# Kernel optimization log

Hardware: AMD Instinct MI355X
Metric: run time of the kernel (lower is better)

The kernel has to match this reference:

```python
"""Two layers of a hybrid autoregressive decoder trunk.

Layer i uses token mixer (i mod 2): layer 0 is a causal multi-scale pooling mixer
(PoolFormer style), layer 1 is MoBA block-sparse attention with learned top-k block
choice and a T5 relative-position bias. Every mixer is followed by a dense squared-ReLU
MLP. Every sub-layer is pre-RMSNorm, adaLN-modulated (shift, scale, gate) by a
per-sequence conditioning vector c, and added to the residual stream. A final RMSNorm
is applied at the end.

Inputs:  x (BATCH, SEQ, D_MODEL) float32, c (BATCH, D_MODEL) float32, plus parameters.
Output:  (BATCH, SEQ, D_MODEL).
"""
import math
import jax, jax.numpy as jnp
from jax import lax

D_MODEL = 1024
BATCH = 4
SEQ = 8192
DEPTH = 2

N_MIXERS = 2
N_POOL_LAYERS = (DEPTH + 1) // 2
N_MOBA_LAYERS = DEPTH // 2
POOL_WINDOWS = (2, 4, 8, 16)
N_POOL_GROUPS = len(POOL_WINDOWS)
POOL_GROUP = D_MODEL // N_POOL_GROUPS
HEAD_DIM = 64
N_HEADS = D_MODEL // HEAD_DIM
MOBA_BLOCK = 256
MOBA_TOPK = 3
Q_CHUNK = 128
NUM_BUCKETS = 32
MAX_DISTANCE = 1024
D_FF = 4 * D_MODEL
EPS = 1e-6


def rmsnorm(x, g):
    xf = x.astype(jnp.float32)
    y = xf * lax.rsqrt(jnp.mean(xf * xf, axis=-1, keepdims=True) + EPS)
    return (y * g.astype(jnp.float32)).astype(x.dtype)


def modulate(h, shift, scale):
    return h * (1 + scale[:, None, :]) + shift[:, None, :]


def t5_bucket(dist):
    """Causal (unidirectional) T5 bucket of a non-negative int32 distance."""
    max_exact = NUM_BUCKETS // 2
    nf = jnp.maximum(dist, 1).astype(jnp.float32)
    large = max_exact + (jnp.log(nf / max_exact) / math.log(MAX_DISTANCE / max_exact)
                         * (NUM_BUCKETS - max_exact)).astype(jnp.int32)
    large = jnp.minimum(large, NUM_BUCKETS - 1)
    return jnp.where(dist < max_exact, dist, large)


def pool_mixer(h, w_pool, pool_scale):
    """Causal multi-scale pooling: per channel group g, trailing mean over POOL_WINDOWS[g]
    positions (count excludes positions before the sequence start) minus the token,
    then a per-group linear map and a per-channel scale."""
    B, S, D = h.shape
    hf = h.astype(jnp.float32)
    cs = jnp.concatenate([jnp.zeros((B, 1, D), jnp.float32), jnp.cumsum(hf, axis=1)], axis=1)
    t = jnp.arange(S)
    groups = []
    for g, w in enumerate(POOL_WINDOWS):
        sl = slice(g * POOL_GROUP, (g + 1) * POOL_GROUP)
        cs_g = cs[:, :, sl]
        lo = jnp.maximum(t + 1 - w, 0)
        win_sum = cs_g[:, 1:] - jnp.take(cs_g, lo, axis=1)
        cnt = jnp.minimum(t + 1, w).astype(jnp.float32)[None, :, None]
        groups.append(win_sum / cnt - hf[:, :, sl])
    pooled = jnp.stack(groups, axis=2)
    y = jnp.einsum('bsgi,gio->bsgo', pooled, w_pool.astype(jnp.float32)).reshape(B, S, D)
    return (y * pool_scale.astype(jnp.float32)).astype(h.dtype)


def moba_attention(h, w_qkv, w_o, rel_bias):
    """MoBA: per head, each query scores every fully-past key block by q . mean(k_block),
    keeps the top min(3, #past blocks) plus its own block (causal inside), and attends
    over the gathered blocks' keys/values with a T5 relative-position bias."""
    B, S, D = h.shape
    H, Dh, BL = N_HEADS, HEAD_DIM, MOBA_BLOCK
    qkv = h @ w_qkv
    q, k, v = jnp.split(qkv, 3, axis=-1)
    q = q.reshape(B, S, H, Dh).transpose(0, 2, 1, 3)
    k = k.reshape(B, S, H, Dh).transpose(0, 2, 1, 3)
    v = v.reshape(B, S, H, Dh).transpose(0, 2, 1, 3)
    nb = -(-S // BL)
    pad = nb * BL - S
    kb = jnp.pad(k, ((0, 0), (0, 0), (0, pad), (0, 0))).reshape(B, H, nb, BL, Dh)
    vb = jnp.pad(v, ((0, 0), (0, 0), (0, pad), (0, 0))).reshape(B, H, nb, BL, Dh)
    kmean = jnp.mean(kb.astype(jnp.float32), axis=3)
    top = min(MOBA_TOPK, nb - 1)
    scale = HEAD_DIM ** -0.5
    rb = rel_bias.astype(jnp.float32)
    rbT = rb.T
    bi = jnp.arange(B)[:, None, None]
    hi = jnp.arange(H)[None, :, None]
    hi4 = jnp.arange(H)[None, :, None, None]
    n_chunks = S // Q_CHUNK

    def chunk_fn(ci):
        s0 = ci * Q_CHUNK
        qf = lax.dynamic_slice_in_dim(q, s0, Q_CHUNK, axis=2).astype(jnp.float32)
        tq = s0 + jnp.arange(Q_CHUNK)
        own = s0 // BL
        k_own = lax.dynamic_index_in_dim(kb, own, axis=2, keepdims=False)
        v_own = lax.dynamic_index_in_dim(vb, own, axis=2, keepdims=False)
        dist_own = tq[:, None] - (own * BL + jnp.arange(BL))[None, :]
        bias_own = rb[t5_bucket(jnp.maximum(dist_own, 0))].transpose(2, 0, 1)[None]
        logit_own = jnp.einsum('bhqd,bhkd->bhqk', qf, k_own.astype(jnp.float32)) * scale + bias_own
        logit_own = jnp.where((dist_own >= 0)[None, None], logit_own, -jnp.inf)
        logits = []
        sel = []
        if top > 0:
            gate = jnp.einsum('bhqd,bhnd->bhqn', qf, kmean)
            past = jnp.arange(nb) < own
            gate = jnp.where(past[None, None, None], gate, -jnp.inf)
            _, idx = lax.top_k(gate, top)
            for r in range(top):
                idx_r = idx[..., r]
                k_sel = kb[bi, hi, idx_r]
                kpos = idx_r[..., None] * BL + jnp.arange(BL)
                dist = tq[None, None, :, None] - kpos
                bias_r = rbT[hi4, t5_bucket(jnp.maximum(dist, 0))]
                lg = jnp.einsum('bhqd,bhqkd->bhqk', qf, k_sel.astype(jnp.float32)) * scale + bias_r
                lg = jnp.where((idx_r < own)[..., None], lg, -jnp.inf)
                logits.append(lg)
                sel.append(idx_r)
        logits.append(logit_own)
        p = jax.nn.softmax(jnp.concatenate(logits, axis=-1), axis=-1)
        out = jnp.einsum('bhqk,bhkd->bhqd', p[..., top * BL:], v_own.astype(jnp.float32))
        for r in range(top):
            v_sel = vb[bi, hi, sel[r]]
            out = out + jnp.einsum('bhqk,bhqkd->bhqd', p[..., r * BL:(r + 1) * BL],
                                   v_sel.astype(jnp.float32))
        return out.astype(h.dtype)

    o = lax.map(chunk_fn, jnp.arange(n_chunks))
    o = o.transpose(1, 0, 3, 2, 4).reshape(B, S, D)
    return o @ w_o


def squared_relu_mlp(h, w_up, w_down):
    a = jax.nn.relu(h @ w_up)
    return (a * a) @ w_down


def setup_inputs(seed: int = 0) -> dict:
    key = jax.random.key(seed)
    ks = jax.random.split(key, 16)
    f32 = jnp.float32
    D = D_MODEL
    nrm = lambda k, shape, s: jax.random.normal(k, shape, f32) * s
    return {
        "x": nrm(ks[0], (BATCH, SEQ, D), 1.0),
        "c": nrm(ks[1], (BATCH, D), 1.0),
        "rel_bias": nrm(ks[2], (NUM_BUCKETS, N_HEADS), 0.5),
        "w_mod": nrm(ks[3], (DEPTH, D, 6 * D), 0.5 * D ** -0.5),
        "b_mod": nrm(ks[4], (DEPTH, 6 * D), 0.02),
        "norm_mix": 1.0 + nrm(ks[5], (DEPTH, D), 0.02),
        "norm_mlp": 1.0 + nrm(ks[6], (DEPTH, D), 0.02),
        "w_pool": nrm(ks[7], (N_POOL_LAYERS, N_POOL_GROUPS, POOL_GROUP, POOL_GROUP), POOL_GROUP ** -0.5),
        "pool_scale": 1.0 + nrm(ks[8], (N_POOL_LAYERS, D), 0.05),
        "w_qkv": nrm(ks[9], (N_MOBA_LAYERS, D, 3 * D), D ** -0.5),
        "w_o": nrm(ks[10], (N_MOBA_LAYERS, D, D), D ** -0.5),
        "w_up": nrm(ks[11], (DEPTH, D, D_FF), D ** -0.5),
        "w_down": nrm(ks[12], (DEPTH, D_FF, D), D_FF ** -0.5),
        "norm_final": 1.0 + nrm(ks[13], (D,), 0.02),
    }


def reference(x, c, rel_bias, w_mod, b_mod, norm_mix, norm_mlp, w_pool, pool_scale,
              w_qkv, w_o, w_up, w_down, norm_final):
    c_act = jax.nn.silu(c)
    for i in range(DEPTH):
        mod = c_act @ w_mod[i] + b_mod[i]
        sh1, sc1, g1, sh2, sc2, g2 = jnp.split(mod, 6, axis=-1)
        h = modulate(rmsnorm(x, norm_mix[i]), sh1, sc1)
        if i % N_MIXERS == 0:
            y = pool_mixer(h, w_pool[i // N_MIXERS], pool_scale[i // N_MIXERS])
        else:
            y = moba_attention(h, w_qkv[i // N_MIXERS], w_o[i // N_MIXERS], rel_bias)
        x = x + g1[:, None, :] * y
        h = modulate(rmsnorm(x, norm_mlp[i]), sh2, sc2)
        x = x + g2[:, None, :] * squared_relu_mlp(h, w_up[i], w_down[i])
    return rmsnorm(x, norm_final)
```

## Files before the change

kernel.hip:

```cpp
#include <hip/hip_runtime.h>
#include <utility>
#include <cstdio>
#include <cstdint>

__device__ __forceinline__ float shx(float v, int m, int lane) { return __builtin_bit_cast(float, __builtin_amdgcn_ds_bpermute((lane ^ m) << 2, __builtin_bit_cast(int, v))); }
__device__ __forceinline__ unsigned shup(unsigned v, int o, int lane) { return (unsigned)__builtin_amdgcn_ds_bpermute(((lane - o) & 63) << 2, (int)v); }
__device__ __forceinline__ size_t hm_off(size_t row, int b, int h) { return (row + (size_t)(15 * b + h) * 8192) * 64; }
__device__ __forceinline__ int lane_id() { unsigned z = 0u; asm volatile("" : "+s"(z)); return (int)__builtin_amdgcn_mbcnt_hi(~0u, __builtin_amdgcn_mbcnt_lo(~0u, z)); }

namespace pg8 {
#define PG8_LAS __attribute__((address_space(3)))
#define PG8_GAS __attribute__((address_space(1)))
typedef unsigned short bf16_t;
typedef short bf16x8 __attribute__((ext_vector_type(8)));
typedef float f32x4 __attribute__((ext_vector_type(4)));
typedef unsigned u32x4 __attribute__((ext_vector_type(4)));
constexpr int BM = 256, BK = 64, HALF = 128, HTB = HALF * BK * 2, STAGE_BYTES = 8 * HTB, NXCD = 8, WGM = 8;

__host__ __device__ __forceinline__ int lds_byte(int r, int c) { const int st = (r >> 4) * 2 + (c >> 5), rr = r & 15, cc = c & 31, ob = rr * 64 + cc * 2; return st * 1024 + (ob ^ (((ob >> 9) & 1) << 5)); }
__host__ __device__ __forceinline__ void stage_rc(int b, int& R, int& C) { const int st = b / 1024, sb = b % 1024, swz = sb ^ (((sb >> 9) & 1) << 5); R = (st >> 1) * 16 + swz / 64; C = (st & 1) * 32 + (swz % 64) / 2; }
__host__ __device__ __forceinline__ int perm32(int rho) { const int n = rho >> 4, i = rho & 15; return 8 * (i >> 2) + 4 * n + (i & 3); }

struct Unit { int pm, pn; };
struct Gemm { const PG8_GAS bf16_t* A; const PG8_GAS bf16_t* Bt; int M, N, K, lda, a_pn_off, a_tileb; size_t b_bstride = 0; };

struct StaticOrder {
    int nM, nN, nwg, G, c;
    __host__ __device__ void init(int M, int N, int G_, int c_) { nM = M / BM; nN = N / BM; nwg = nM * nN; G = G_; c = c_; }
    __host__ __device__ bool next(int i, Unit& u) const {
        const long L = (long)i * G + c; if (L >= nwg) return false;
        int wgid = (int)L; { const int q = nwg / NXCD, r = nwg % NXCD, xcd = wgid % NXCD, off = wgid / NXCD; wgid = (xcd < r ? xcd * (q + 1) : r * (q + 1) + (xcd - r) * q) + off; }
        const int nig = WGM * nN, gid = wgid / nig, fm = gid * WGM, gsz = (nM - fm) < WGM ? (nM - fm) : WGM;
        u.pm = fm + ((wgid % nig) % gsz); u.pn = (wgid % nig) / gsz; return true;
    }
};

__device__ __forceinline__ unsigned cvt_pk_bf16(float lo, float hi) { unsigned r; asm volatile("v_cvt_pk_bf16_f32 %0, %1, %2" : "=v"(r) : "v"(lo), "v"(hi)); return r; }

constexpr int SEQ_ = 8192;
constexpr float EPS_ = 1e-6f;
constexpr float C2_ = 0.125f * 1.4426950408889634f;


__device__ __forceinline__ float row_rstd(const PG8_GAS float* SS, int row, int fq, int fr) {
    const f32x4 s4 = *(const PG8_GAS f32x4*)(SS + (size_t)row * 16 + 4 * fq);
    float s = (s4[0] + s4[1]) + (s4[2] + s4[3]);
    const int ln = fq * 16 + fr; s += shx(s, 16, ln); s += shx(s, 32, ln);
    return rsqrtf(s * (1.0f / 1024.0f) + EPS_);
}

constexpr int RSTD_TAB_OFF = 132096;
__device__ __forceinline__ void fill_rstd_tab(PG8_LAS unsigned char* ldsbase, int par, const PG8_GAS float* SS, int pm, int wid, int lane) {
    if (lane < 32) { const int r = wid * 32 + lane; const PG8_GAS f32x4* p = (const PG8_GAS f32x4*)(SS + (size_t)(pm * BM + r) * 16);
        const f32x4 a = p[0], b = p[1], c = p[2], d = p[3];
        const float g0 = (a[0] + a[1]) + (a[2] + a[3]), g1 = (b[0] + b[1]) + (b[2] + b[3]), g2 = (c[0] + c[1]) + (c[2] + c[3]), g3 = (d[0] + d[1]) + (d[2] + d[3]);
        ((PG8_LAS float*)(ldsbase + RSTD_TAB_OFF + par * 1024))[r] = rsqrtf(((g0 + g1) + (g2 + g3)) * (1.0f / 1024.0f) + EPS_); }
}
__device__ __forceinline__ f32x4 bf_lo4(const u32x4& w) { return (f32x4){__builtin_bit_cast(float, w.x << 16), __builtin_bit_cast(float, w.x & 0xffff0000u), __builtin_bit_cast(float, w.y << 16), __builtin_bit_cast(float, w.y & 0xffff0000u)}; }
__device__ __forceinline__ f32x4 bf_hi4(const u32x4& w) { return (f32x4){__builtin_bit_cast(float, w.z << 16), __builtin_bit_cast(float, w.z & 0xffff0000u), __builtin_bit_cast(float, w.w << 16), __builtin_bit_cast(float, w.w & 0xffff0000u)}; }
struct EpiRes {
    static constexpr bool PERM = true, NEEDS_RSTD = false;
    const PG8_GAS bf16_t* Rb; PG8_GAS bf16_t* Xb; const PG8_GAS float* gate; const PG8_GAS float* cscale; PG8_GAS float* SS;
    __device__ __forceinline__ void operator()(f32x4 (&acc)[2][2][4][2], const Unit& u, int wr, int wc, int fr, int fq) const {
        const int b = u.pm >> 5, colb = u.pn * BM + wc * 32 + 8 * fq, row0 = u.pm * BM + wr * 64 + fr;
        float ssq[2][4];
#pragma unroll
        for (int bj = 0; bj < 2; ++bj) {
            f32x4 gt[2];
#pragma unroll
            for (int n = 0; n < 2; ++n) { const int col = colb + bj * HALF + 4 * n;
                f32x4 gv = *(const PG8_GAS f32x4*)(gate + b * 6144 + col); if (cscale) gv = gv * *(const PG8_GAS f32x4*)(cscale + col); gt[n] = gv; }
#pragma unroll
            for (int ai = 0; ai < 2; ++ai)
#pragma unroll
                for (int m = 0; m < 4; ++m) { const size_t off = ((size_t)(u.pm * 4 + u.pn) * 256 + (wr * 64 + fr + ai * HALF + m * 16)) * 256 + (wc * 32 + 8 * fq + bj * HALF);
                    const u32x4 rw = *(const PG8_GAS u32x4*)(Rb + off); const f32x4 r0 = bf_lo4(rw), r1 = bf_hi4(rw);
                    const f32x4 y0 = r0 + gt[0] * acc[ai][bj][m][0], y1 = r1 + gt[1] * acc[ai][bj][m][1];
                    u32x4 xw; xw.x = cvt_pk_bf16(y0[0], y0[1]); xw.y = cvt_pk_bf16(y0[2], y0[3]); xw.z = cvt_pk_bf16(y1[0], y1[1]); xw.w = cvt_pk_bf16(y1[2], y1[3]);
                    *(PG8_GAS u32x4*)(Xb + off) = xw;
                    const f32x4 x0 = bf_lo4(xw), x1 = bf_hi4(xw);
                    const float q = (x0[0] * x0[0] + x0[1] * x0[1]) + (x0[2] * x0[2] + x0[3] * x0[3]) + (x1[0] * x1[0] + x1[1] * x1[1]) + (x1[2] * x1[2] + x1[3] * x1[3]);
                    ssq[ai][m] = (bj == 0) ? q : ssq[ai][m] + q;
                }
        }
#pragma unroll
        for (int ai = 0; ai < 2; ++ai)
#pragma unroll
            for (int m = 0; m < 4; ++m) { float q = ssq[ai][m]; q += shx(q, 16, fq * 16 + fr); q += shx(q, 32, fq * 16 + fr); if (fq == 0) SS[(size_t)(row0 + ai * HALF + m * 16) * 16 + u.pn * 4 + wc] = q; }
    }
};

struct EpiFinal {
    static constexpr bool PERM = true, NEEDS_RSTD = false;
    const PG8_GAS bf16_t* R; PG8_GAS float* OUT; const PG8_GAS float* gate; const PG8_GAS float* gfin; PG8_GAS float* SS; PG8_GAS unsigned* cnt;
    __device__ __forceinline__ void operator()(f32x4 (&acc)[2][2][4][2], const Unit& u, int wr, int wc, int fr_, int fq_) const {
        int fr = fr_, fq = fq_; asm volatile("" : "+v"(fr), "+v"(fq));
        const int b = u.pm >> 5, colb = u.pn * BM + wc * 32 + 8 * fq, row0 = u.pm * BM + wr * 64 + fr, ln = fq * 16 + fr;
        float ssq[2][4];
#pragma unroll
        for (int bj = 0; bj < 2; ++bj) {
            const f32x4 gt0 = *(const PG8_GAS f32x4*)(gate + b * 6144 + colb + bj * HALF), gt1 = *(const PG8_GAS f32x4*)(gate + b * 6144 + colb + bj * HALF + 4);
#pragma unroll
            for (int ai = 0; ai < 2; ++ai)
#pragma unroll
                for (int m = 0; m < 4; ++m) { const size_t off = (size_t)(row0 + ai * HALF + m * 16) * 1024 + colb + bj * HALF;
                    const u32x4 rw = *(const PG8_GAS u32x4*)(R + ((size_t)(u.pm * 4 + u.pn) * 256 + (wr * 64 + fr + ai * HALF + m * 16)) * 256 + (wc * 32 + 8 * fq + bj * HALF));
                    const f32x4 x0 = bf_lo4(rw) + gt0 * acc[ai][bj][m][0], x1 = bf_hi4(rw) + gt1 * acc[ai][bj][m][1];
                    acc[ai][bj][m][0] = x0; acc[ai][bj][m][1] = x1;
                    const float q = (x0[0] * x0[0] + x0[1] * x0[1]) + (x0[2] * x0[2] + x0[3] * x0[3]) + (x1[0] * x1[0] + x1[1] * x1[1]) + (x1[2] * x1[2] + x1[3] * x1[3]);
                    ssq[ai][m] = (bj == 0) ? q : ssq[ai][m] + q;
                    asm volatile("" : "+v"(acc[ai][bj][m][0]), "+v"(acc[ai][bj][m][1]), "+v"(ssq[ai][m]));
                    if (m & 1) asm volatile("" ::: "memory"); }
        }
#pragma unroll
        for (int ai = 0; ai < 2; ++ai)
#pragma unroll
            for (int m = 0; m < 4; ++m) { float q = ssq[ai][m]; q += shx(q, 16, ln); q += shx(q, 32, ln);
                if (fq == 0) __hip_atomic_store(SS + (size_t)(row0 + ai * HALF + m * 16) * 16 + u.pn * 4 + wc, q, __ATOMIC_RELAXED, __HIP_MEMORY_SCOPE_AGENT); }
        asm volatile("s_waitcnt vmcnt(0)" ::: "memory");
        PG8_GAS unsigned* c = cnt + 64 * u.pm;
        if (ln == 0) (void)__hip_atomic_fetch_add(c, 1u, __ATOMIC_RELAXED, __HIP_MEMORY_SCOPE_AGENT);
        for (unsigned sp = 0; sp < (1u << 22); ++sp) { if ((unsigned)__builtin_amdgcn_readfirstlane((int)__hip_atomic_load(c, __ATOMIC_RELAXED, __HIP_MEMORY_SCOPE_AGENT)) >= 32u) break; __builtin_amdgcn_s_sleep(2); }
        int row1 = row0, colc = colb; asm volatile("" : "+v"(row1), "+v"(colc));
        float rs[2][4];
#pragma unroll
        for (int ai = 0; ai < 2; ++ai)
#pragma unroll
            for (int m = 0; m < 4; ++m) { const PG8_GAS float* sp4 = SS + (size_t)(row1 + ai * HALF + m * 16) * 16 + 4 * fq;
                float t = (__hip_atomic_load(sp4, __ATOMIC_RELAXED, __HIP_MEMORY_SCOPE_AGENT) + __hip_atomic_load(sp4 + 1, __ATOMIC_RELAXED, __HIP_MEMORY_SCOPE_AGENT))
                        + (__hip_atomic_load(sp4 + 2, __ATOMIC_RELAXED, __HIP_MEMORY_SCOPE_AGENT) + __hip_atomic_load(sp4 + 3, __ATOMIC_RELAXED, __HIP_MEMORY_SCOPE_AGENT));
                t += shx(t, 16, ln); t += shx(t, 32, ln); rs[ai][m] = rsqrtf(t * (1.0f / 1024.0f) + EPS_); }
#pragma unroll
        for (int bj = 0; bj < 2; ++bj) {
            const f32x4 g0 = *(const PG8_GAS f32x4*)(gfin + colc + bj * HALF), g1 = *(const PG8_GAS f32x4*)(gfin + colc + bj * HALF + 4);
#pragma unroll
            for (int ai = 0; ai < 2; ++ai)
#pragma unroll
                for (int m = 0; m < 4; ++m) { const size_t off = (size_t)(row1 + ai * HALF + m * 16) * 1024 + colc + bj * HALF;
                    *(PG8_GAS f32x4*)(OUT + off) = acc[ai][bj][m][0] * rs[ai][m] * g0; *(PG8_GAS f32x4*)(OUT + off + 4) = acc[ai][bj][m][1] * rs[ai][m] * g1; }
        }
    }
};

struct EpiUp {
    static constexpr bool PERM = true;
    static constexpr bool NEEDS_RSTD = true;
    const PG8_GAS float* SS; const PG8_GAS float* bias; PG8_GAS bf16_t* O; int ldc; PG8_LAS unsigned char* ldsb; int par;
    __device__ __forceinline__ void operator()(f32x4 (&acc)[2][2][4][2], const Unit& u, int wr, int wc, int fr, int fq) const {
        const int b = u.pm >> 5, colb = u.pn * BM + wc * 32 + 8 * fq, row0 = u.pm * BM + wr * 64 + fr;
        float rs[2][4];
#pragma unroll
        for (int ai = 0; ai < 2; ++ai)
#pragma unroll
            for (int m = 0; m < 4; ++m) rs[ai][m] = ((const PG8_LAS float*)(ldsb + RSTD_TAB_OFF + par * 1024))[wr * 64 + fr + ai * HALF + m * 16];
#pragma unroll
        for (int bj = 0; bj < 2; ++bj) {
            const f32x4 bv0 = *(const PG8_GAS f32x4*)(bias + (size_t)b * ldc + colb + bj * HALF), bv1 = *(const PG8_GAS f32x4*)(bias + (size_t)b * ldc + colb + bj * HALF + 4);
#pragma unroll
            for (int ai = 0; ai < 2; ++ai)
#pragma unroll
                for (int m = 0; m < 4; ++m) { f32x4 v0 = acc[ai][bj][m][0] * rs[ai][m] + bv0, v1 = acc[ai][bj][m][1] * rs[ai][m] + bv1;
#pragma unroll
                    for (int j = 0; j < 4; ++j) { v0[j] = fmaxf(v0[j], 0.f); v1[j] = fmaxf(v1[j], 0.f); }
                    v0 = v0 * v0; v1 = v1 * v1;
                    u32x4 w; w.x = cvt_pk_bf16(v0[0], v0[1]); w.y = cvt_pk_bf16(v0[2], v0[3]); w.z = cvt_pk_bf16(v1[0], v1[1]); w.w = cvt_pk_bf16(v1[2], v1[3]);
                    *(PG8_GAS u32x4*)(O + ((size_t)(u.pm * 16 + u.pn) * 256 + (wr * 64 + fr + ai * HALF + m * 16)) * 256 + (wc * 32 + 8 * fq + bj * HALF)) = w; }
        }
    }
};

struct EpiQKV {
    static constexpr bool PERM = true;
    static constexpr bool NEEDS_RSTD = true;
    const PG8_GAS float* SS; const PG8_GAS float* bias; PG8_GAS bf16_t* Q; size_t split_stride; PG8_GAS float* KMP; PG8_LAS unsigned char* ldsb; int par;
    __device__ __forceinline__ void operator()(f32x4 (&acc)[2][2][4][2], const Unit& u, int wr, int wc, int fr, int fq) const {
        const int b = u.pm >> 5, t = u.pn >> 2, colt = (u.pn & 3) * BM + wc * 32 + 8 * fq, colb = u.pn * BM + wc * 32 + 8 * fq, row0 = u.pm * BM + wr * 64 + fr;
        PG8_GAS bf16_t* base = Q + (size_t)t * split_stride; const float sc = (t == 0) ? C2_ : 1.0f;
        float rs[2][4];
#pragma unroll
        for (int ai = 0; ai < 2; ++ai)
#pragma unroll
            for (int m = 0; m < 4; ++m) rs[ai][m] = ((const PG8_LAS float*)(ldsb + RSTD_TAB_OFF + par * 1024))[wr * 64 + fr + ai * HALF + m * 16];
#pragma unroll
        for (int bj = 0; bj < 2; ++bj) {
            const f32x4 bv0 = *(const PG8_GAS f32x4*)(bias + (size_t)b * 3072 + colb + bj * HALF), bv1 = *(const PG8_GAS f32x4*)(bias + (size_t)b * 3072 + colb + bj * HALF + 4);
            f32x4 cs0 = {0.f, 0.f, 0.f, 0.f}, cs1 = cs0;
#pragma unroll
            for (int ai = 0; ai < 2; ++ai)
#pragma unroll
                for (int m = 0; m < 4; ++m) { f32x4 v0 = acc[ai][bj][m][0] * rs[ai][m] + bv0, v1 = acc[ai][bj][m][1] * rs[ai][m] + bv1;
                    cs0 += v0; cs1 += v1; v0 = v0 * sc; v1 = v1 * sc;
                    u32x4 w; w.x = cvt_pk_bf16(v0[0], v0[1]); w.y = cvt_pk_bf16(v0[2], v0[3]); w.z = cvt_pk_bf16(v1[0], v1[1]); w.w = cvt_pk_bf16(v1[2], v1[3]);
                    *(PG8_GAS u32x4*)(base + hm_off((size_t)(row0 + ai * HALF + m * 16), b, (colt + bj * HALF) >> 6) + ((colt + bj * HALF) & 63)) = w; }
            if (t == 1) {
#pragma unroll
                for (int o = 1; o < 16; o <<= 1) {
#pragma unroll
                    for (int j = 0; j < 4; ++j) { cs0[j] += shx(cs0[j], o, fq * 16 + fr); cs1[j] += shx(cs1[j], o, fq * 16 + fr); } }
                if (fr == 0) { PG8_GAS float* kp = KMP + ((size_t)u.pm * 2 + wr) * 1024 + colt + bj * HALF; *(f32x4*)kp = cs0; *(PG8_GAS f32x4*)(kp + 4) = cs1; }
            }
        }
    }
};

template <class Epi, class Sched, bool ALIGN_EPI>
__device__ __forceinline__ void gemm_phase(PG8_LAS unsigned char* lds, const Gemm g, const Sched& S, const Epi& E_, int wave_id) {
    Epi E = E_;
    int tid = wave_id * 64 + lane_id(); asm volatile("" : "+v"(tid));
    const int wid = __builtin_amdgcn_readfirstlane(tid >> 6), lane = tid & 63, wr = wid >> 2, wc = wid & 3, fr = lane & 15, fq = lane >> 4;
    const int K = g.K, nt = K / BK, lda = g.lda;
    unsigned voffA[2], voffB[2];
#pragma unroll
    for (int i = 0; i < 2; ++i) { int R, C; stage_rc(tid * 16 + i * 8192, R, C); const int Rb = Epi::PERM ? ((R & ~31) + perm32(R & 31)) : R;
        voffA[i] = (unsigned)(R * lda + C) * 2u; voffB[i] = (unsigned)(Rb * K + C) * 2u; }
    const size_t kstep = (size_t)(BK * 2);
    const size_t hstepA = (size_t)HALF * lda * 2, tstepA = (g.a_tileb == 512) ? 2 * hstepA : (size_t)(K / 256) * g.a_tileb, hstepB = (size_t)HALF * K * 2, tstepB = 2 * hstepB;
    const size_t tileb = (size_t)g.a_tileb;
#define PG8_KOFF(t) ((size_t)((t) >> 2) * tileb + (size_t)((t) & 3) * 128)
    const unsigned ldsw = (unsigned)wid * 1024u;
    const int aoff = lds_byte(wr * 64 + fr, fq * 8), boff = lds_byte(wc * 32 + fr, fq * 8);
#define PG8_SA(b, h) (((b) * 2 + (h)) * HTB)
#define PG8_SB(b, h) ((4 + (b) * 2 + (h)) * HTB)
#define PG8_STAGE(bufoff, gbase, voff) do { _Pragma("unroll") for (int _i = 0; _i < 2; ++_i) \
        __builtin_amdgcn_global_load_lds((const PG8_GAS unsigned*)((const PG8_GAS char*)(gbase) + (voff)[_i]), (PG8_LAS unsigned*)(lds + (bufoff) + ldsw + _i * 8192), 16, 0, 0); } while (0)
#define PG8_LDA(dst, b, h) do { _Pragma("unroll") for (int m = 0; m < 4; ++m) _Pragma("unroll") for (int k = 0; k < 2; ++k) dst[m][k] = *(const PG8_LAS bf16x8*)(lds + PG8_SA(b, h) + aoff + m * 2048 + k * 1024); } while (0)
#define PG8_LDB(dst, b, h) do { _Pragma("unroll") for (int n = 0; n < 2; ++n) _Pragma("unroll") for (int k = 0; k < 2; ++k) dst[n][k] = *(const PG8_LAS bf16x8*)(lds + PG8_SB(b, h) + boff + n * 2048 + k * 1024); } while (0)
#define PG8_MMA(ai, bj, At, Bt) do { __builtin_amdgcn_s_setprio(1); _Pragma("unroll") for (int m = 0; m < 4; ++m) _Pragma("unroll") for (int n = 0; n < 2; ++n) _Pragma("unroll") for (int k = 0; k < 2; ++k) \
        acc[ai][bj][m][n] = __builtin_amdgcn_mfma_f32_16x16x32_bf16(Bt[n][k], At[m][k], acc[ai][bj][m][n], 0, 0, 0); __builtin_amdgcn_s_setprio(0); } while (0)
#define PG8_WAIT_V(n) asm volatile("s_waitcnt vmcnt(" #n ")" ::: "memory")
#define PG8_WAIT_L(n) asm volatile("s_waitcnt lgkmcnt(" #n ")" ::: "memory")
#define PG8_BAR __builtin_amdgcn_s_barrier()
#define PG8_SCHED __builtin_amdgcn_sched_barrier(0)
    Unit cur, nxt; int ui = 0;
    if (!S.next(0, cur)) return;
    int rpar = 0;
    if constexpr (Epi::NEEDS_RSTD) { fill_rstd_tab(lds, 0, E.SS, cur.pm, wid, lane); E.par = 0; }
    f32x4 acc[2][2][4][2];
#pragma unroll
    for (int a = 0; a < 2; ++a)
#pragma unroll
        for (int b = 0; b < 2; ++b)
#pragma unroll
            for (int m = 0; m < 4; ++m)
#pragma unroll
                for (int n = 0; n < 2; ++n) acc[a][b][m][n] = (f32x4){0.f, 0.f, 0.f, 0.f};
    bf16x8 At[4][2], B0[2][2], B1[2][2];
    const PG8_GAS char* cA = (const PG8_GAS char*)g.A + (size_t)cur.pm * tstepA + (size_t)cur.pn * g.a_pn_off * 2; const PG8_GAS char* cB = (const PG8_GAS char*)g.Bt + (size_t)cur.pn * tstepB + (size_t)(cur.pm >> 5) * g.b_bstride;
    PG8_STAGE(PG8_SB(0, 0), cB, voffB); PG8_STAGE(PG8_SB(0, 1), cB + hstepB, voffB); PG8_STAGE(PG8_SA(0, 0), cA, voffA); PG8_STAGE(PG8_SA(0, 1), cA + hstepA, voffA);
    if (wr == 1) PG8_BAR;
    PG8_WAIT_V(2); PG8_BAR;
    PG8_STAGE(PG8_SB(1, 0), cB + kstep, voffB); PG8_STAGE(PG8_SA(1, 0), cA + kstep, voffA); PG8_STAGE(PG8_SB(1, 1), cB + hstepB + kstep, voffB);
    PG8_WAIT_V(6); PG8_BAR;
    for (;;) {
        const bool has_next = S.next(ui + 1, nxt);
        const PG8_GAS char* nA = has_next ? (const PG8_GAS char*)g.A + (size_t)nxt.pm * tstepA + (size_t)nxt.pn * g.a_pn_off * 2 : cA; const PG8_GAS char* nB = has_next ? (const PG8_GAS char*)g.Bt + (size_t)nxt.pn * tstepB + (size_t)(nxt.pm >> 5) * g.b_bstride : cB;
        for (int t = 0; t < nt; t += 2) {
            const bool last = (t == nt - 2);
            const PG8_GAS char* a1 = cA + PG8_KOFF(t + 1);
            const PG8_GAS char* a2 = last ? nA : cA + PG8_KOFF(t + 2); const PG8_GAS char* b2 = last ? nB : cB + (size_t)(t + 2) * kstep;
            const PG8_GAS char* a3 = a2 + kstep; const PG8_GAS char* b3 = b2 + kstep;
            PG8_LDB(B0, 0, 0); PG8_LDB(B1, 0, 1); PG8_SCHED; PG8_LDA(At, 0, 0); PG8_STAGE(PG8_SA(1, 1), a1 + hstepA, voffA);
            PG8_WAIT_V(8); PG8_WAIT_L(0); PG8_BAR; PG8_MMA(0, 0, At, B0); PG8_MMA(0, 1, At, B1); PG8_BAR; PG8_SCHED;
            PG8_LDA(At, 0, 1); PG8_STAGE(PG8_SB(0, 0), b2, voffB); PG8_STAGE(PG8_SB(0, 1), b2 + hstepB, voffB); PG8_STAGE(PG8_SA(0, 0), a2, voffA);
            PG8_WAIT_V(8); PG8_WAIT_L(0); PG8_BAR; PG8_MMA(1, 0, At, B0); PG8_MMA(1, 1, At, B1); PG8_BAR; PG8_SCHED;
            PG8_LDB(B0, 1, 0); PG8_LDB(B1, 1, 1); PG8_SCHED; PG8_LDA(At, 1, 0); PG8_STAGE(PG8_SA(0, 1), a2 + hstepA, voffA);
            PG8_WAIT_V(8); PG8_WAIT_L(0); PG8_BAR; PG8_MMA(0, 0, At, B0); PG8_MMA(0, 1, At, B1); PG8_BAR; PG8_SCHED;
            PG8_LDA(At, 1, 1); PG8_STAGE(PG8_SB(1, 0), b3, voffB); PG8_STAGE(PG8_SB(1, 1), b3 + hstepB, voffB); PG8_STAGE(PG8_SA(1, 0), a3, voffA);
            PG8_WAIT_V(8); PG8_WAIT_L(0); PG8_BAR; PG8_MMA(1, 0, At, B0); PG8_MMA(1, 1, At, B1); PG8_BAR; PG8_SCHED;
        }
        if constexpr (ALIGN_EPI) { if (wr == 0) PG8_BAR; }
        if constexpr (Epi::NEEDS_RSTD) E.par = rpar;
        E(acc, cur, wr, wc, fr, fq);
        if constexpr (Epi::NEEDS_RSTD) { if (has_next && nxt.pm != cur.pm) { rpar ^= 1; fill_rstd_tab(lds, rpar, E.SS, nxt.pm, wid, lane); } }
        if (!has_next) break;
#pragma unroll
        for (int a = 0; a < 2; ++a)
#pragma unroll
            for (int b = 0; b < 2; ++b)
#pragma unroll
                for (int m = 0; m < 4; ++m)
#pragma unroll
                    for (int n = 0; n < 2; ++n) acc[a][b][m][n] = (f32x4){0.f, 0.f, 0.f, 0.f};
        cur = nxt; cA = nA; cB = nB; ++ui;
        if constexpr (ALIGN_EPI) { if (wr == 1) PG8_BAR; }
    }
    PG8_WAIT_V(0);
    if constexpr (!ALIGN_EPI) { if (wr == 0) PG8_BAR; }
    PG8_BAR;
#undef PG8_KOFF
#undef PG8_SA
#undef PG8_SB
#undef PG8_STAGE
#undef PG8_LDA
#undef PG8_LDB
#undef PG8_MMA
#undef PG8_WAIT_V
#undef PG8_WAIT_L
#undef PG8_BAR
#undef PG8_SCHED
}
}

constexpr int NWAVES = 8;
constexpr int BATCH = 4, SEQ = 8192, D = 1024, NH = 16, HD = 64, FF = 4096, M = BATCH * SEQ, NQKV = 3 * D, NBLK = 32, BLK = 256;
constexpr float EPS = 1e-6f;
constexpr float LOG2E = 1.4426950408889634f;

constexpr size_t MiB = 1u << 20;
constexpr size_t WS_CTL = 0, CTL_ZERO_BYTES = 1 * MiB;
constexpr size_t WS_MOD = 1 * MiB;
constexpr size_t WS_BIAS_UP0 = WS_MOD + 256 * 1024;
constexpr size_t WS_BIAS_QKV = WS_BIAS_UP0 + 64 * 1024;
constexpr size_t WS_BIAS_UP1 = WS_BIAS_QKV + 64 * 1024;
constexpr size_t WS_KMP = 2 * MiB;
constexpr size_t WS_SS = 3 * MiB;
constexpr size_t WS_WPOOL = 6 * MiB, WS_WQKV = 8 * MiB, WS_WO = 14 * MiB, WS_WUP0 = 16 * MiB, WS_WUP1 = 24 * MiB, WS_WDN0 = 32 * MiB, WS_WDN1 = 40 * MiB;
constexpr size_t WS_XNA = 48 * MiB, WS_XNB = 112 * MiB;
constexpr size_t WS_WSUP0 = 112 * MiB, WS_WSUP1 = 144 * MiB;
constexpr size_t OUT_WSQKV = 96 * MiB;
constexpr size_t WS_HB = 176 * MiB;
constexpr size_t WS_Q = 176 * MiB, WS_K = 240 * MiB, WS_V = 304 * MiB;
constexpr size_t WS_PL = 496 * MiB;
constexpr size_t WS_CNT = 503 * MiB;
constexpr size_t WS_KBM = 503 * MiB + 512 * 1024;
constexpr size_t WS_POB = 48 * MiB;
constexpr size_t WS_SEG = 368 * MiB;
constexpr size_t WS_XR = 432 * MiB;
constexpr size_t WS_O = 368 * MiB;
constexpr size_t WS_DUMP = 504 * MiB;
constexpr size_t WS_END = 506 * MiB;
constexpr int CW_BAR = 4096;
constexpr int CW_FIN = 24576;
constexpr int CW_TOT = 16384;

constexpr int RING_OFF = 0, RING_BYTES = 131072;
constexpr int LDSCTL_OFF = RING_BYTES, MISC_OFF = LDSCTL_OFF + 320;
constexpr int LDS_BYTES = 151552;

#define GAS __attribute__((address_space(1)))
#define LAS __attribute__((address_space(3)))
typedef unsigned short bf16;
typedef unsigned v4u __attribute__((ext_vector_type(4)));
typedef unsigned v2u __attribute__((ext_vector_type(2)));
typedef float f32x4 __attribute__((ext_vector_type(4)));
typedef GAS unsigned gu32;
#define RLX_AGENT __ATOMIC_RELAXED, __HIP_MEMORY_SCOPE_AGENT
#define LDS_WAIT() asm volatile("s_waitcnt lgkmcnt(0)" ::: "memory")
__device__ __forceinline__ unsigned f2bf(float f) { unsigned u = __builtin_bit_cast(unsigned, f); return (u + 0x7fffu + ((u >> 16) & 1u)) >> 16; }
__device__ __forceinline__ unsigned pk2(float lo, float hi) { return f2bf(lo) | (f2bf(hi) << 16); }
__device__ __forceinline__ float bf2f(unsigned short v) { return __builtin_bit_cast(float, (unsigned)v << 16); }

#define XB_TMO      128
#define XB_XCNT(j)  (256  + 64 * (j))
#define XB_XSUB(j)  (1280 + 64 * (j))
#define XB_XGEN(j)  (2304 + 64 * (j))
#define XB_TOP      3328
#define XB_TOPGEN   3392
#define XCD_BAR_WORDS 3456
#define XB_SPIN_CAP (1u << 18)
__device__ __forceinline__ unsigned xb_ld(GAS unsigned* p)              { return __hip_atomic_load(p, __ATOMIC_RELAXED, __HIP_MEMORY_SCOPE_AGENT); }
__device__ __forceinline__ unsigned xb_add(GAS unsigned* p, unsigned v) { return __hip_atomic_fetch_add(p, v, __ATOMIC_RELAXED, __HIP_MEMORY_SCOPE_AGENT); }
__device__ __forceinline__ unsigned xb_xcc_id() { return (unsigned)__builtin_amdgcn_s_getreg((3 << 11) | 20) & 0xFu; }
#define XB_SPIN(cond, bar) do { unsigned _sp = 0; while (cond) { __builtin_amdgcn_s_sleep(1); \
    if ((++_sp & 255u) == 0u) { if (xb_ld(&(bar)[XB_TMO])) break; if (_sp > XB_SPIN_CAP) { (void)xb_add(&(bar)[XB_TMO], 1u); break; } } } } while (0)
struct XcdBarrier { GAS unsigned* bar; unsigned x; volatile LAS unsigned* st; int wave; };
__device__ __forceinline__ XcdBarrier xcd_barrier_post(GAS unsigned* bar, volatile LAS unsigned* st) {
    XcdBarrier b; b.bar = bar; b.x = xb_xcc_id(); b.st = st;
    if (threadIdx.x == 0) (void)xb_add(&bar[XB_XCNT(b.x)], 1u);
    return b;
}
__device__ __forceinline__ void xcd_barrier_complete(GAS unsigned* bar, unsigned x, unsigned& nloc, unsigned& nx) {
    const unsigned G = gridDim.x * gridDim.y * gridDim.z;
    unsigned sum, cnt, mine, sp = 0u;
    for (;;) {
        sum = 0u; cnt = 0u; mine = 0u;
#pragma unroll
        for (unsigned j = 0; j < 16; ++j) { const unsigned c = xb_ld(&bar[XB_XCNT(j)]); sum += c; cnt += (c > 0u) ? 1u : 0u; mine = (j == x) ? c : mine; }
        if (sum == G) break;
        __builtin_amdgcn_s_sleep(1);
        if ((++sp & 255u) == 0u) { if (xb_ld(&bar[XB_TMO])) break; if (sp > XB_SPIN_CAP) { (void)xb_add(&bar[XB_TMO], 1u); break; } }
    }
    nloc = mine > 0u ? mine : 1u; nx = cnt > 0u ? cnt : 1u;
}
__device__ __forceinline__ void xcd_barrier(const XcdBarrier& b) {
    asm volatile("s_waitcnt vmcnt(0)" ::: "memory");
    __syncthreads();
    if (b.wave == 0 && lane_id() == 0) {
        GAS unsigned* bar = b.bar; asm volatile("" : "+s"(bar));
        const unsigned bx = xb_xcc_id();
        __builtin_amdgcn_s_waitcnt(0);
        unsigned nloc = b.st[0], nx = b.st[1];
        if (nloc == 0u) { xcd_barrier_complete(bar, bx, nloc, nx); b.st[0] = nloc; b.st[1] = nx; }
        const unsigned old = xb_add(&bar[XB_XSUB(bx)], 1u);
        const unsigned gen = old / nloc;
        if (old + 1u == (gen + 1u) * nloc) {
            __builtin_amdgcn_fence(__ATOMIC_RELEASE, "agent");
            asm volatile("s_waitcnt vmcnt(0)" ::: "memory");
            const unsigned og = xb_add(&bar[XB_TOP], 1u);
            const unsigned tg = og / nx;
            if (og + 1u == (tg + 1u) * nx) xb_add(&bar[XB_TOPGEN], 1u);
            else XB_SPIN(xb_ld(&bar[XB_TOPGEN]) == tg, bar);
            __builtin_amdgcn_fence(__ATOMIC_ACQUIRE, "agent");
            xb_add(&bar[XB_XGEN(bx)], 1u);
            asm volatile("s_waitcnt vmcnt(0)" ::: "memory");
        } else {
            XB_SPIN(xb_ld(&bar[XB_XGEN(bx)]) == gen, bar);
            __builtin_amdgcn_fence(__ATOMIC_ACQUIRE, "agent");
            asm volatile("s_waitcnt vmcnt(0)" ::: "memory");
        }
    }
    __syncthreads();
}

struct Args { const GAS float* in[14]; GAS float* out; GAS unsigned char* ws; };
struct Frame {
    LAS unsigned char* lds; int tid, lane, wave, vcu, G;
    const GAS float *x, *c, *rel_bias, *w_mod, *b_mod, *norm_mix, *norm_mlp, *w_pool, *pool_scale, *w_qkv, *w_o, *w_up, *w_down, *norm_final;
    GAS float* out; GAS unsigned char* ws;
};
__device__ __forceinline__ float wave_sum(float v) {
#pragma unroll
    for (int o = 1; o < 64; o <<= 1) v += __shfl_xor(v, o);
    return v;
}

struct TItem { const GAS float* W; GAS bf16* WT; int K, N, row_off, item; };
__device__ __forceinline__ void tload(const TItem& I, f32x4 (&t)[8], int lane) {
    const int nblk = I.N / 32, kb = I.item / nblk, nb = I.item % nblk, k0 = 64 * kb, n0 = 32 * nb;
#pragma unroll
    for (int i = 0; i < 8; ++i) t[i] = *(const GAS f32x4*)(I.W + (size_t)(k0 + 8 * i + (lane >> 3)) * I.N + n0 + 4 * (lane & 7));
}
__device__ __forceinline__ void tstore(const TItem& I, const f32x4 (&t)[8], LAS float* scr, int lane) {
    const int nblk = I.N / 32, kb = I.item / nblk, nb = I.item % nblk, k0 = 64 * kb, n0 = 32 * nb;
#pragma unroll
    for (int i = 0; i < 8; ++i) { LAS float* d = scr + (8 * i + (lane >> 3)) * 33 + 4 * (lane & 7); d[0] = t[i][0]; d[1] = t[i][1]; d[2] = t[i][2]; d[3] = t[i][3]; }
    LDS_WAIT(); asm volatile("" ::: "memory");
    const int c = lane & 7;
#pragma unroll
    for (int j = 0; j < 4; ++j) { const int n = (lane >> 3) + 8 * j; const LAS float* s = scr + (8 * c) * 33 + n;
        v4u o; o.x = pk2(s[0 * 33], s[1 * 33]); o.y = pk2(s[2 * 33], s[3 * 33]); o.z = pk2(s[4 * 33], s[5 * 33]); o.w = pk2(s[6 * 33], s[7 * 33]);
        *(GAS v4u*)(I.WT + (size_t)(I.row_off + n0 + n) * I.K + k0 + 8 * c) = o; }
    LDS_WAIT(); asm volatile("" ::: "memory");
}
__device__ __forceinline__ void p0_prologue(Frame& F) {
    if (F.vcu < 192) {
        LAS float* cact = (LAS float*)(F.lds + 67584);
        LAS float* red = (LAS float*)(F.lds + 67584 + 16384);
        const int l = F.vcu / 96, j0 = (F.vcu % 96) * 64;
        for (int i = F.tid; i < 4096; i += NWAVES * 64) { const float v = F.c[i]; cact[i] = v / (1.f + __expf(-v)); }
        __syncthreads();
        const int sub = F.lane >> 4, c4 = F.lane & 15;
        f32x4 a0 = {0.f, 0.f, 0.f, 0.f}, a1 = a0, a2 = a0, a3 = a0;
        const GAS float* wb = F.w_mod + (size_t)l * 1024 * 6144 + j0 + 4 * c4;
#pragma unroll
        for (int it = 0; it < 32; ++it) { const int k = 32 * it + 4 * F.wave + sub; const f32x4 wv = *(const GAS f32x4*)(wb + (size_t)k * 6144);
            a0 += wv * cact[k]; a1 += wv * cact[1024 + k]; a2 += wv * cact[2048 + k]; a3 += wv * cact[3072 + k]; }
#pragma unroll
        for (int j = 0; j < 4; ++j) { a0[j] += __shfl_xor(a0[j], 16); a0[j] += __shfl_xor(a0[j], 32); a1[j] += __shfl_xor(a1[j], 16); a1[j] += __shfl_xor(a1[j], 32);
            a2[j] += __shfl_xor(a2[j], 16); a2[j] += __shfl_xor(a2[j], 32); a3[j] += __shfl_xor(a3[j], 16); a3[j] += __shfl_xor(a3[j], 32); }
        if (sub == 0) { LAS f32x4* r4 = (LAS f32x4*)(red + F.wave * 256); r4[0 * 16 + c4] = a0; r4[1 * 16 + c4] = a1; r4[2 * 16 + c4] = a2; r4[3 * 16 + c4] = a3; }
        __syncthreads();
        if (F.tid < 256) { const int b = F.tid >> 6, col = F.tid & 63; float s = 0.f;
#pragma unroll
            for (int w = 0; w < 8; ++w) s += red[w * 256 + b * 64 + col];
            ((GAS float*)(F.ws + WS_MOD))[(l * 4 + b) * 6144 + j0 + col] = s + F.b_mod[l * 6144 + j0 + col]; }
    }
    LAS float* scr = (LAS float*)(F.lds + RING_OFF + F.wave * 8448);
    const int gw = F.vcu * NWAVES + F.wave, NGW = F.G * NWAVES;
    constexpr int I_POOL = 4 * 32, I_QKV = 16 * 96, I_O = 16 * 32, I_UP = 16 * 128, I_DN = 64 * 32;
    constexpr int NITEMS = I_POOL + I_QKV + I_O + 2 * I_UP + 2 * I_DN;
    auto desc = [&](int it) -> TItem {
        int r = it;
        if (r < I_POOL) { const int g = r / 32; return TItem{F.w_pool + (size_t)g * 65536, (GAS bf16*)(F.ws + WS_WPOOL), 256, 256, g * 256, r % 32}; } r -= I_POOL;
        if (r < I_QKV) return TItem{F.w_qkv, (GAS bf16*)(F.ws + WS_WQKV), D, NQKV, 0, r}; r -= I_QKV;
        if (r < I_O) return TItem{F.w_o, (GAS bf16*)(F.ws + WS_WO), D, D, 0, r}; r -= I_O;
        if (r < 2 * I_UP) { const int l = r / I_UP; return TItem{F.w_up + (size_t)l * D * FF, (GAS bf16*)(F.ws + (l ? WS_WUP1 : WS_WUP0)), D, FF, 0, r % I_UP}; } r -= 2 * I_UP;
        const int l = r / I_DN; return TItem{F.w_down + (size_t)l * FF * D, (GAS bf16*)(F.ws + (l ? WS_WDN1 : WS_WDN0)), FF, D, 0, r % I_DN};
    };
    f32x4 ta[8], tb[8], tc[8], td[8];
    int it = gw;
    if (it < NITEMS) { TItem c0 = desc(it), c1 = c0; bool h1 = it + NGW < NITEMS; tload(c0, ta, F.lane); if (h1) { c1 = desc(it + NGW); tload(c1, tb, F.lane); }
        for (;;) {
            const int i2 = it + 2 * NGW, i3 = it + 3 * NGW; const bool h2 = i2 < NITEMS, h3 = i3 < NITEMS; TItem n0 = c0, n1 = c1;
            if (h2) { n0 = desc(i2); tload(n0, tc, F.lane); }
            if (h3) { n1 = desc(i3); tload(n1, td, F.lane); }
            tstore(c0, ta, scr, F.lane);
            if (h1) tstore(c1, tb, scr, F.lane);
            if (!h2) break;
#pragma unroll
            for (int i = 0; i < 8; ++i) { ta[i] = tc[i]; tb[i] = td[i]; }
            c0 = n0; c1 = n1; h1 = h3; it = i2;
        } }
}

__device__ __forceinline__ void p1_bias(Frame& F) {
    const int gw = F.vcu * NWAVES + F.wave, NGW = F.G * NWAVES;
    const GAS float* MOD = (const GAS float*)(F.ws + WS_MOD);
#pragma unroll 1
    for (int seg = 0; seg < 3; ++seg) {
        const GAS bf16* wt; const GAS float* sh; GAS float* dst; int N; GAS bf16* wsc; const GAS float* gam;
        if (seg == 0) { N = 4096; wt = (const GAS bf16*)(F.ws + WS_WUP0); sh = MOD + 3072; dst = (GAS float*)(F.ws + WS_BIAS_UP0); wsc = (GAS bf16*)(F.ws + WS_WSUP0); gam = F.norm_mlp; }
        else if (seg == 1) { N = 3072; wt = (const GAS bf16*)(F.ws + WS_WQKV); sh = MOD + 4 * 6144; dst = (GAS float*)(F.ws + WS_BIAS_QKV); wsc = (GAS bf16*)((GAS unsigned char*)F.out + OUT_WSQKV); gam = F.norm_mix + D; }
        else { N = 4096; wt = (const GAS bf16*)(F.ws + WS_WUP1); sh = MOD + 4 * 6144 + 3072; dst = (GAS float*)(F.ws + WS_BIAS_UP1); wsc = (GAS bf16*)(F.ws + WS_WSUP1); gam = F.norm_mlp + D; }
        int n = gw; if (n >= N) continue;
        float shv[4][16], gv[4][16];
#pragma unroll
        for (int b = 0; b < 4; ++b) { const GAS f32x4* sp = (const GAS f32x4*)(sh + b * 6144 + F.lane * 16); const GAS f32x4* cp = (const GAS f32x4*)(sh + 1024 + b * 6144 + F.lane * 16); const GAS f32x4* gp = (const GAS f32x4*)(gam + F.lane * 16);
#pragma unroll
            for (int j = 0; j < 4; ++j) { const f32x4 sv = sp[j], cv = cp[j], g4 = gp[j];
#pragma unroll
                for (int i = 0; i < 4; ++i) { shv[b][4 * j + i] = sv[i]; gv[b][4 * j + i] = g4[i] * (1.0f + cv[i]); } } }
        v4u w0 = *(const GAS v4u*)(wt + (size_t)n * 1024 + F.lane * 16), w1 = *(const GAS v4u*)(wt + (size_t)n * 1024 + F.lane * 16 + 8);
        for (;;) {
            const int nn = n + NGW; const bool hn = nn < N; v4u x0 = w0, x1 = w1;
            if (hn) { x0 = *(const GAS v4u*)(wt + (size_t)nn * 1024 + F.lane * 16); x1 = *(const GAS v4u*)(wt + (size_t)nn * 1024 + F.lane * 16 + 8); }
            float wf[16];
#pragma unroll
            for (int j = 0; j < 4; ++j) { wf[2 * j] = __builtin_bit_cast(float, w0[j] << 16); wf[2 * j + 1] = __builtin_bit_cast(float, w0[j] & 0xffff0000u);
                wf[8 + 2 * j] = __builtin_bit_cast(float, w1[j] << 16); wf[8 + 2 * j + 1] = __builtin_bit_cast(float, w1[j] & 0xffff0000u); }
#pragma unroll
            for (int b = 0; b < 4; ++b) { float s = 0.f;
#pragma unroll
                for (int i = 0; i < 16; ++i) s += wf[i] * shv[b][i];
                s = wave_sum(s); if (F.lane == 0) dst[b * N + n] = s;
                unsigned pk[8];
#pragma unroll
                for (int i = 0; i < 8; ++i) pk[i] = pg8::cvt_pk_bf16(wf[2 * i] * gv[b][2 * i], wf[2 * i + 1] * gv[b][2 * i + 1]);
                GAS v4u* wp = (GAS v4u*)(wsc + ((size_t)b * N + n) * 1024 + F.lane * 16); wp[0] = (v4u){pk[0], pk[1], pk[2], pk[3]}; wp[1] = (v4u){pk[4], pk[5], pk[6], pk[7]}; }
            if (!hn) break;
            w0 = x0; w1 = x1; n = nn;
        }
    }
}
__device__ __forceinline__ void p1_pool(Frame& F) {
    LAS float* ring = (LAS float*)(F.lds + RING_OFF);
    const GAS float* MOD = (const GAS float*)(F.ws + WS_MOD); GAS bf16* XN = (GAS bf16*)(F.ws + WS_XNA); GAS bf16* XR = (GAS bf16*)(F.ws + WS_XR);
    for (int run = F.vcu; run < M / 128; run += F.G) {
        const int t0 = run * 128, s0 = t0 % SEQ, b = t0 / SEQ;
        f32x4 gam[4];
#pragma unroll
        for (int j = 0; j < 4; ++j) gam[j] = *(const GAS f32x4*)(F.norm_mix + 4 * (F.lane + 64 * j));
        const int c4 = F.tid & 255, rh = F.tid >> 8, gi = c4 >> 6, w = 2 << gi;
        const f32x4 sc1 = *(const GAS f32x4*)(MOD + b * 6144 + 1024 + 4 * c4) + 1.0f;
        f32x4 v[2][4];
        const GAS float* xb = F.x + (size_t)b * SEQ * D + 4 * F.lane;
        int st = (s0 > 0 ? -1 : 0);
#pragma unroll
        for (int rr = 0; rr < 2; ++rr)
#pragma unroll
            for (int j = 0; j < 4; ++j) v[rr][j] = *(const GAS f32x4*)(xb + (size_t)(s0 + 16 * st + 2 * F.wave + rr) * D + 256 * j);
        for (; st < 8; ++st) {
            if (st >= 0) {
#pragma unroll
                for (int rr = 0; rr < 2; ++rr)
#pragma unroll
                    for (int j = 0; j < 4; ++j) { v2u o2; o2.x = pk2(v[rr][j][0], v[rr][j][1]); o2.y = pk2(v[rr][j][2], v[rr][j][3]);
                        { const size_t trow = (size_t)b * SEQ + s0 + 16 * st + 2 * F.wave + rr; *(GAS v2u*)(XR + (((trow >> 8) * 4 + j) * 256 + (trow & 255)) * 256 + 4 * F.lane) = o2; } } }
            float ss0 = 0.f, ss1 = 0.f;
#pragma unroll
            for (int j = 0; j < 4; ++j) { ss0 += (v[0][j][0] * v[0][j][0] + v[0][j][1] * v[0][j][1]) + (v[0][j][2] * v[0][j][2] + v[0][j][3] * v[0][j][3]);
                ss1 += (v[1][j][0] * v[1][j][0] + v[1][j][1] * v[1][j][1]) + (v[1][j][2] * v[1][j][2] + v[1][j][3] * v[1][j][3]); }
#pragma unroll
            for (int o = 1; o < 64; o <<= 1) { ss0 += __shfl_xor(ss0, o); ss1 += __shfl_xor(ss1, o); }
            const float rs0 = rsqrtf(ss0 * (1.0f / D) + EPS), rs1 = rsqrtf(ss1 * (1.0f / D) + EPS);
            { const int sr = s0 + 16 * st + 2 * F.wave;
#pragma unroll
              for (int j = 0; j < 4; ++j) { *(LAS f32x4*)(ring + (sr & 31) * 1024 + 4 * (F.lane + 64 * j)) = v[0][j] * rs0 * gam[j]; *(LAS f32x4*)(ring + ((sr + 1) & 31) * 1024 + 4 * (F.lane + 64 * j)) = v[1][j] * rs1 * gam[j]; } }
            if (st + 1 < 8) {
#pragma unroll
                for (int rr = 0; rr < 2; ++rr)
#pragma unroll
                    for (int j = 0; j < 4; ++j) v[rr][j] = *(const GAS f32x4*)(xb + (size_t)(s0 + 16 * (st + 1) + 2 * F.wave + rr) * D + 256 * j); }
            __syncthreads();
            if (st >= 0) {
                const int sA = s0 + 16 * st + 8 * rh;
                f32x4 sum = {0.f, 0.f, 0.f, 0.f};
                { const int cnt0 = (sA < w) ? sA : w; for (int i = 1; i <= cnt0; ++i) sum += *(const LAS f32x4*)(ring + ((sA - i) & 31) * 1024 + 4 * c4); }
#pragma unroll
                for (int r = 0; r < 8; ++r) { const int s = sA + r; const f32x4 cur = *(const LAS f32x4*)(ring + (s & 31) * 1024 + 4 * c4);
                    sum += cur; if (s >= w) sum -= *(const LAS f32x4*)(ring + ((s - w) & 31) * 1024 + 4 * c4);
                    const float inv = 1.0f / (float)((s + 1 < w) ? s + 1 : w);
                    const f32x4 p = (sum * inv - cur) * sc1;
                    v2u o; o.x = pk2(p[0], p[1]); o.y = pk2(p[2], p[3]);
                    *(GAS v2u*)(XN + ((size_t)b * SEQ + s) * D + 4 * c4) = o; }
            }
            __syncthreads();
        }
    }
}

__device__ __forceinline__ int t5_bucket(int dist) {
    if (dist < 16) return dist;
    int b = 16;
    b += (dist >= 21); b += (dist >= 27); b += (dist >= 35); b += (dist >= 46); b += (dist >= 59); b += (dist >= 77); b += (dist >= 99); b += (dist >= 128);
    b += (dist >= 166); b += (dist >= 216); b += (dist >= 280); b += (dist >= 363); b += (dist >= 470); b += (dist >= 609); b += (dist >= 790);
    return b;
}
namespace att {
typedef short bf16x8 __attribute__((ext_vector_type(8)));
typedef short s16x4 __attribute__((ext_vector_type(4)));
typedef short v4i16_t __attribute__((ext_vector_type(4)));
typedef float f32x16 __attribute__((ext_vector_type(16)));
typedef float f32x2_t __attribute__((ext_vector_type(2)));
typedef __bf16 bf16x2_t __attribute__((ext_vector_type(2)));
typedef LAS const char* lds_cptr;
constexpr int L_K = 0, L_V = 32768, L_LUT = 132096, L_QI = 141312, L_CUM = 142336, L_PRE = 142592;
constexpr int LUTN = 2304;
__device__ __forceinline__ int crow(int r, int hi) { return (r & 3) + 8 * (r >> 2) + 4 * hi; }
__device__ __forceinline__ unsigned cvtpk(float lo, float hi) { f32x2_t v = {lo, hi}; bf16x2_t b = __builtin_convertvector(v, bf16x2_t); return __builtin_bit_cast(unsigned, b); }
__device__ __forceinline__ s16x4 vtr(lds_cptr p) { return __builtin_bit_cast(s16x4, __builtin_amdgcn_ds_read_tr16_b64_v4i16((LAS v4i16_t*)p)); }
__device__ __forceinline__ float swap_add(float v) { auto rr = __builtin_amdgcn_permlane32_swap(__float_as_uint(v), __float_as_uint(v), false, false); return __uint_as_float(rr[0]) + __uint_as_float(rr[1]); }

__device__ __forceinline__ void load_kv(LAS unsigned char* lds, const GAS bf16* Kb, const GAS bf16* Vb, int b, int h, int n, int w, int lane) {
#pragma unroll
    for (int t = 0; t < 4; ++t) {
        const size_t kr = (size_t)b * SEQ + n * BLK + 64 * t + lane, vr = (size_t)b * SEQ + n * BLK + 64 * t + 16 * (w & 3) + (lane >> 2);
        const v4u kv = *(const GAS v4u*)(Kb + hm_off(kr, b, h) + w * 8);
        const v4u vv = *(const GAS v4u*)(Vb + hm_off(vr, b, h) + (w >> 2) * 32 + (lane & 3) * 8);
        *(LAS v4u*)(lds + L_K + t * 8192 + w * 1024 + lane * 16) = kv;
        *(LAS v4u*)(lds + L_V + t * 8192 + w * 1024 + lane * 16) = vv;
    }
}
__device__ __forceinline__ void build_lut(LAS unsigned char* lds, const GAS float* rel_bias, int h, int tid) {
    for (int i = tid; i < LUTN; i += NWAVES * 64) ((LAS float*)(lds + L_LUT))[i] = (i <= 2047) ? rel_bias[t5_bucket(2047 - i) * NH + h] * LOG2E : 0.f;
}
__device__ __forceinline__ void qk_tile(f32x16& p0, f32x16& p1, lds_cptr Kt, const bf16x8* qr, const f32x16& cinit, int r32, int hi) {
    const unsigned kb0 = (unsigned)(r32 * 128 + ((hi ^ ((r32 >> 1) & 7)) * 16));
#pragma unroll
    for (int d0 = 0; d0 < 4; ++d0) {
        const bf16x8 b0 = *(LAS const bf16x8*)(Kt + (kb0 ^ (unsigned)(d0 * 32))), b1 = *(LAS const bf16x8*)(Kt + (kb0 ^ (unsigned)(d0 * 32)) + 4096);
        if (d0 == 0) { p0 = __builtin_amdgcn_mfma_f32_32x32x16_bf16(b0, qr[0], cinit, 0, 0, 0); p1 = __builtin_amdgcn_mfma_f32_32x32x16_bf16(b1, qr[0], cinit, 0, 0, 0); }
        else { p0 = __builtin_amdgcn_mfma_f32_32x32x16_bf16(b0, qr[d0], p0, 0, 0, 0); p1 = __builtin_amdgcn_mfma_f32_32x32x16_bf16(b1, qr[d0], p1, 0, 0, 0); }
    }
}
template <bool BIAS, bool MASK>
__device__ __forceinline__ void softmax_tile(f32x16& p0, f32x16& p1, LAS const float* lutp, int jt, int qrel, int hi, float& l, v4u* pa) {
#pragma unroll
    for (int r = 0; r < 16; ++r) { const int ko = 64 * jt + (r & 3) + 8 * (r >> 2);
        if (BIAS) { p0[r] += lutp[ko]; p1[r] += lutp[ko + 32]; }
        if (MASK) { const int kv = ko + 4 * hi; if (kv > qrel) p0[r] = -INFINITY; if (kv + 32 > qrel) p1[r] = -INFINITY; }
        p0[r] = __builtin_amdgcn_exp2f(p0[r]); p1[r] = __builtin_amdgcn_exp2f(p1[r]); }
    float s = 0.f;
#pragma unroll
    for (int r = 0; r < 16; ++r) s += p0[r] + p1[r];
    l += s;
    pa[0] = (v4u){cvtpk(p0[0], p0[1]), cvtpk(p0[2], p0[3]), cvtpk(p0[4], p0[5]), cvtpk(p0[6], p0[7])};
    pa[1] = (v4u){cvtpk(p0[8], p0[9]), cvtpk(p0[10], p0[11]), cvtpk(p0[12], p0[13]), cvtpk(p0[14], p0[15])};
    pa[2] = (v4u){cvtpk(p1[0], p1[1]), cvtpk(p1[2], p1[3]), cvtpk(p1[4], p1[5]), cvtpk(p1[6], p1[7])};
    pa[3] = (v4u){cvtpk(p1[8], p1[9]), cvtpk(p1[10], p1[11]), cvtpk(p1[12], p1[13]), cvtpk(p1[14], p1[15])};
}
__device__ __forceinline__ void pv_tile(f32x16* o, lds_cptr Vt, unsigned vo0, const v4u* pa) {
#pragma unroll
    for (int d0 = 0; d0 < 2; ++d0)
#pragma unroll
        for (int ks = 0; ks < 4; ++ks) { const s16x4 lo = vtr(Vt + (vo0 ^ (unsigned)(d0 * 64)) + ks * 2048), hi = vtr(Vt + (vo0 ^ (unsigned)(d0 * 64)) + ks * 2048 + 1024);
            const bf16x8 vf = (bf16x8){lo[0], lo[1], lo[2], lo[3], hi[0], hi[1], hi[2], hi[3]};
            o[d0] = __builtin_amdgcn_mfma_f32_32x32x16_bf16(vf, __builtin_bit_cast(bf16x8, pa[ks]), o[d0], 0, 0, 0); }
}
__device__ __forceinline__ void qk_half(f32x16& p, lds_cptr Kt, int s, const bf16x8* qr, const f32x16& cinit, int r32, int hi) {
    lds_cptr kb = Kt + hi * 1024 + r32 * 16 + s * 512;
#pragma unroll
    for (int d0 = 0; d0 < 4; ++d0) { const bf16x8 b0 = *(LAS const bf16x8*)(kb + d0 * 2048);
        if (d0 == 0) p = __builtin_amdgcn_mfma_f32_32x32x16_bf16(b0, qr[0], cinit, 0, 0, 0); else p = __builtin_amdgcn_mfma_f32_32x32x16_bf16(b0, qr[d0], p, 0, 0, 0); }
}
template <bool BIAS>
__device__ __forceinline__ void softmax_half(f32x16& p, LAS const float* lutp, int jt, int s, float& l, v4u& pa0, v4u& pa1) {
#pragma unroll
    for (int r = 0; r < 16; ++r) { const int ko = 64 * jt + 32 * s + (r & 3) + 8 * (r >> 2);
        if (BIAS) p[r] += lutp[ko];
        p[r] = __builtin_amdgcn_exp2f(p[r]); }
    float sm = 0.f;
#pragma unroll
    for (int r = 0; r < 16; ++r) sm += p[r];
    l += sm;
    pa0 = (v4u){cvtpk(p[0], p[1]), cvtpk(p[2], p[3]), cvtpk(p[4], p[5]), cvtpk(p[6], p[7])};
    pa1 = (v4u){cvtpk(p[8], p[9]), cvtpk(p[10], p[11]), cvtpk(p[12], p[13]), cvtpk(p[14], p[15])};
}
__device__ __forceinline__ void pv_half(f32x16* o, lds_cptr vp, int s, const v4u& pa0, const v4u& pa1) {
#pragma unroll
    for (int d0 = 0; d0 < 2; ++d0)
#pragma unroll
        for (int kk = 0; kk < 2; ++kk) { const int ks = 2 * s + kk; const s16x4 lo = vtr(vp + d0 * 4096 + ks * 1024), hi = vtr(vp + d0 * 4096 + ks * 1024 + 512);
            const bf16x8 vf = (bf16x8){lo[0], lo[1], lo[2], lo[3], hi[0], hi[1], hi[2], hi[3]};
            o[d0] = __builtin_amdgcn_mfma_f32_32x32x16_bf16(vf, __builtin_bit_cast(bf16x8, kk ? pa1 : pa0), o[d0], 0, 0, 0); }
}
struct SlotD { int kind, t, idx; };
__device__ __forceinline__ constexpr SlotD slot_desc(int g) {
    if (g < 4) return SlotD{0, 0, g};
    if (g < 8) return SlotD{0, 1, g - 4};
    if (g < 56) { const int tt = (g - 8) / 8 + 1, i = (g - 8) % 8; return (i & 1) ? SlotD{1, tt - 1, i >> 1} : SlotD{0, tt + 1, i >> 1}; }
    if (g < 60) return SlotD{1, 6, g - 56};
    return SlotD{1, 7, g - 60};
}
template <bool BIAS>
struct TileMath {
    f32x16 P[2]; unsigned pk[2][8]; v4u fr[3]; f32x2_t lv[4]; float e0, e1, l0, l1;
    f32x16* o; lds_cptr Kl, Vl; unsigned kb0, vo0; const bf16x8* qr; const f32x16* cinit; LAS const float* lutp;
    template <int G> __device__ __forceinline__ v4u load_frag() { constexpr SlotD d = slot_desc(G);
        if (d.kind == 0) return *(LAS const v4u*)(Kl + (kb0 ^ (unsigned)(d.idx * 32)) + (d.t >> 1) * 8192 + (d.t & 1) * 4096);
        constexpr int d0 = d.idx >> 1, ks = 2 * (d.t & 1) + (d.idx & 1); lds_cptr vp = Vl + (vo0 ^ (unsigned)(d0 * 64)) + (d.t >> 1) * 8192 + ks * 2048;
        const s16x4 a = vtr(vp), c = vtr(vp + 1024); return __builtin_bit_cast(v4u, (bf16x8){a[0], a[1], a[2], a[3], c[0], c[1], c[2], c[3]}); }
    template <int Q> __device__ __forceinline__ f32x2_t lut_pair() { constexpr int t = Q >> 3, r0 = 2 * (Q & 7), ko = 64 * (t >> 1) + 32 * (t & 1) + (r0 & 3) + 8 * (r0 >> 2); return (f32x2_t){lutp[ko], lutp[ko + 1]}; }
    template <int Q> __device__ __forceinline__ void chunk() { constexpr int t = Q >> 3, c = Q & 7;
        if constexpr (Q > 0) { l0 += e0; l1 += e1; pk[((Q - 1) >> 3) & 1][(Q - 1) & 7] = cvtpk(e0, e1); }
        float x0 = P[t & 1][2 * c], x1 = P[t & 1][2 * c + 1];
        if constexpr (BIAS) { x0 += lv[Q & 3][0]; x1 += lv[Q & 3][1]; if constexpr (Q + 3 < 64) lv[(Q + 3) & 3] = lut_pair<Q + 3>(); }
        e0 = __builtin_amdgcn_exp2f(x0); e1 = __builtin_amdgcn_exp2f(x1); }
    template <int G> __device__ __forceinline__ void slot() {
        if constexpr (G + 2 < 64) fr[(G + 2) % 3] = load_frag<G + 2>();
        { constexpr SlotD d = slot_desc(G); const bf16x8 a = __builtin_bit_cast(bf16x8, fr[G % 3]);
          if constexpr (d.kind == 0) { if constexpr (d.idx == 0) P[d.t & 1] = __builtin_amdgcn_mfma_f32_32x32x16_bf16(a, qr[0], *cinit, 0, 0, 0); else P[d.t & 1] = __builtin_amdgcn_mfma_f32_32x32x16_bf16(a, qr[d.idx], P[d.t & 1], 0, 0, 0); }
          else { constexpr int d0 = d.idx >> 1, kk = d.idx & 1;
              o[d0] = __builtin_amdgcn_mfma_f32_32x32x16_bf16(a, __builtin_bit_cast(bf16x8, (v4u){pk[d.t & 1][4 * kk], pk[d.t & 1][4 * kk + 1], pk[d.t & 1][4 * kk + 2], pk[d.t & 1][4 * kk + 3]}), o[d0], 0, 0, 0); } }
        if constexpr (G >= 4 && G < 8) { chunk<2 * (G - 4)>(); chunk<2 * (G - 4) + 1>(); }
        else if constexpr (G >= 8 && G < 56) chunk<G>();
        else if constexpr (G >= 56 && G < 60) { chunk<56 + 2 * (G - 56)>(); chunk<56 + 2 * (G - 56) + 1>(); if constexpr (G == 59) { l0 += e0; l1 += e1; pk[1][7] = cvtpk(e0, e1); } }
        __builtin_amdgcn_sched_barrier(0);
    }
    template <int... G> __device__ __forceinline__ void run(std::integer_sequence<int, G...>) { (slot<G>(), ...); }
};
template <bool BIAS>
__device__ __forceinline__ void tile_math(f32x16* o, float& l, lds_cptr Kl, lds_cptr Vl, unsigned vo0, const bf16x8* qr, const f32x16& cinit, LAS const float* lutp, int r32, int hi) {
    TileMath<BIAS> T; T.o = o; T.Kl = Kl; T.kb0 = (unsigned)(r32 * 128 + ((hi ^ ((r32 >> 1) & 7)) * 16)); T.Vl = Vl; T.vo0 = vo0; T.qr = qr; T.cinit = &cinit; T.lutp = lutp; T.e0 = T.e1 = T.l0 = T.l1 = 0.f;
    if constexpr (BIAS) { T.lv[0] = T.template lut_pair<0>(); T.lv[1] = T.template lut_pair<1>(); T.lv[2] = T.template lut_pair<2>(); }
    T.fr[0] = T.template load_frag<0>(); T.fr[1] = T.template load_frag<1>();
    __builtin_amdgcn_sched_barrier(0);
    T.run(std::make_integer_sequence<int, 64>{});
    l += T.l0 + T.l1;
}
__device__ __forceinline__ void load_q_raw(bf16x8* qr, const GAS bf16* Qb, size_t qrow, int b, int h, int hi) {
#pragma unroll
    for (int d0 = 0; d0 < 4; ++d0) { const v4u v = *(const GAS v4u*)(Qb + hm_off(qrow, b, h) + d0 * 16 + hi * 8); qr[d0] = __builtin_bit_cast(bf16x8, v); }
}
__device__ __forceinline__ float q_norm2(const bf16x8* qr) {
    float q2 = 0.f;
#pragma unroll
    for (int d0 = 0; d0 < 4; ++d0) { const v4u v = __builtin_bit_cast(v4u, qr[d0]);
#pragma unroll
        for (int j = 0; j < 4; ++j) { const float a = __builtin_bit_cast(float, v[j] << 16), c = __builtin_bit_cast(float, v[j] & 0xffff0000u); q2 += a * a + c * c; } }
    return swap_add(q2);
}

__device__ __forceinline__ float ref_exponent(float q2, float kmax2, float bmax) { return __builtin_sqrtf(q2 * kmax2) * 1.002f + bmax + 0.01f; }
__device__ __forceinline__ void head_bounds(const GAS float* KBM, const GAS float* rel_bias, int bh, int h, int lane, float& kmax2, float& bmax) {
    float k = KBM[bh * 32 + (lane & 31)], bb = rel_bias[(lane & 31) * NH + h] * LOG2E;
#pragma unroll
    for (int o = 1; o < 32; o <<= 1) { k = fmaxf(k, shx(k, o, lane)); bb = fmaxf(bb, shx(bb, o, lane)); }
    kmax2 = k; bmax = bb;
}
__device__ __forceinline__ void store_row(GAS bf16* rowp, const f32x16* o, float scale, int hi, bool act) {
    unsigned w0[8], w1[8];
#pragma unroll
    for (int k = 0; k < 4; ++k) { w0[2 * k] = cvtpk(o[0][4 * k] * scale, o[0][4 * k + 1] * scale); w0[2 * k + 1] = cvtpk(o[0][4 * k + 2] * scale, o[0][4 * k + 3] * scale);
        w1[2 * k] = cvtpk(o[1][4 * k] * scale, o[1][4 * k + 1] * scale); w1[2 * k + 1] = cvtpk(o[1][4 * k + 2] * scale, o[1][4 * k + 3] * scale); }
#pragma unroll
    for (int i = 0; i < 8; ++i) { auto r = __builtin_amdgcn_permlane32_swap(w0[i], w1[i], false, false); w0[i] = r[0]; w1[i] = r[1]; }
    if (act) {
#pragma unroll
        for (int k = 0; k < 4; ++k) *(GAS v4u*)(rowp + 32 * hi + 8 * k) = (v4u){w0[2 * k], w0[2 * k + 1], w1[2 * k], w1[2 * k + 1]}; }
}
__device__ __forceinline__ void add_row(f32x16* o, const GAS bf16* rowp, int hi) {
    v4u v[4];
#pragma unroll
    for (int k = 0; k < 4; ++k) v[k] = *(const GAS v4u*)(rowp + 32 * hi + 8 * k);
#pragma unroll
    for (int k = 0; k < 4; ++k) { auto r0 = __builtin_amdgcn_permlane32_swap(v[k][0], v[k][2], false, false); auto r1 = __builtin_amdgcn_permlane32_swap(v[k][1], v[k][3], false, false);
        o[0][4 * k] += __builtin_bit_cast(float, r0[0] << 16); o[0][4 * k + 1] += __builtin_bit_cast(float, r0[0] & 0xffff0000u);
        o[0][4 * k + 2] += __builtin_bit_cast(float, r1[0] << 16); o[0][4 * k + 3] += __builtin_bit_cast(float, r1[0] & 0xffff0000u);
        o[1][4 * k] += __builtin_bit_cast(float, r0[1] << 16); o[1][4 * k + 1] += __builtin_bit_cast(float, r0[1] & 0xffff0000u);
        o[1][4 * k + 2] += __builtin_bit_cast(float, r1[1] << 16); o[1][4 * k + 3] += __builtin_bit_cast(float, r1[1] & 0xffff0000u); }
}
__device__ __forceinline__ GAS bf16* po_row(GAS unsigned char* ws, GAS float* outbuf, int b, int h, int t, int slot) {
    return (b < 2 ? (GAS bf16*)outbuf : (GAS bf16*)(ws + WS_POB)) + ((((size_t)((b & 1) * 16 + h) * SEQ + t) * 3 + slot) * 64);
}

__device__ __forceinline__ void glds16(const GAS void* gsrc, unsigned lds_dst) {
    unsigned keep;
    asm volatile("s_mov_b32 %0, m0\n\ts_mov_b32 m0, %2\n\ts_nop 0\n\tglobal_load_lds_dwordx4 %1, off\n\ts_mov_b32 m0, %0" : "=&s"(keep) : "v"(gsrc), "s"(lds_dst) : "memory");
}
struct Top3 { float g1, g2, g3; int i1, i2, i3; };
__device__ __forceinline__ void top3_insert(Top3& T, float g, int n) {
    const bool c1 = g > T.g1, c2 = g > T.g2, c3 = g > T.g3;
    T.g3 = c2 ? T.g2 : (c3 ? g : T.g3); T.i3 = c2 ? T.i2 : (c3 ? n : T.i3);
    T.g2 = c1 ? T.g1 : (c2 ? g : T.g2); T.i2 = c1 ? T.i1 : (c2 ? n : T.i2);
    T.g1 = c1 ? g : T.g1;               T.i1 = c1 ? n : T.i1;
}
__device__ __forceinline__ void top3_insert_tie(Top3& T, float g, int n) {
    const bool ok = n >= 0;
    const bool c1 = ok && (g > T.g1 || (g == T.g1 && n < T.i1) || T.i1 < 0), c2 = ok && (g > T.g2 || (g == T.g2 && n < T.i2) || T.i2 < 0), c3 = ok && (g > T.g3 || (g == T.g3 && n < T.i3) || T.i3 < 0);
    T.g3 = c2 ? T.g2 : (c3 ? g : T.g3); T.i3 = c2 ? T.i2 : (c3 ? n : T.i3);
    T.g2 = c1 ? T.g1 : (c2 ? g : T.g2); T.i2 = c1 ? T.i1 : (c2 ? n : T.i2);
    T.g1 = c1 ? g : T.g1;               T.i1 = c1 ? n : T.i1;
}
__device__ __forceinline__ void route(Frame& F) {
    GAS unsigned char* ws = F.ws;
    const GAS bf16* Qb = (const GAS bf16*)(ws + WS_Q); const GAS bf16* Kb = (const GAS bf16*)(ws + WS_K);
    const GAS float* KMP = (const GAS float*)(ws + WS_KMP);
    GAS unsigned short* SEG = (GAS unsigned short*)(ws + WS_SEG); GAS unsigned* CNT = (GAS unsigned*)(ws + WS_CNT); GAS unsigned* TOT = (GAS unsigned*)(ws + WS_CTL) + CW_TOT;
    GAS float* KBM = (GAS float*)(ws + WS_KBM);
    int tid = F.wave * 64 + lane_id(); asm volatile("" : "+v"(tid));
    const int hf = tid >> 8, t = tid & 255, lane = tid & 63, w4 = __builtin_amdgcn_readfirstlane((tid >> 6) & 3), r32 = lane & 31, hi = lane >> 5;
    constexpr int HS = 20480;
    LAS unsigned char* hb = F.lds + __builtin_amdgcn_readfirstlane(hf) * HS;
    LAS unsigned* cntw = (LAS unsigned*)(hb + 16384);
    LAS float* kbw = (LAS float*)(hb + 16384 + 512);
    const int ua = (F.vcu * 2 + hf) >> 6, bh = (F.vcu * 2 + hf) & 63, b = bh >> 4, h = bh & 15;
    auto own_of = [&](int it) -> int { return it == 0 ? ua : it == 1 ? 31 - ua : it == 2 ? 8 + ua : 23 - ua; };
    v4u kreg[8]; float kmreg[8]; bf16x8 qf[2][4];
    auto prefetch = [&](int own) {
        const size_t row0 = (size_t)b * SEQ + own * BLK + 64 * w4;
#pragma unroll
        for (int tq = 0; tq < 2; ++tq)
#pragma unroll
            for (int d0 = 0; d0 < 4; ++d0) qf[tq][d0] = __builtin_bit_cast(bf16x8, *(const GAS v4u*)(Qb + hm_off(row0 + 32 * tq + r32, b, h) + d0 * 16 + hi * 8));
#pragma unroll
        for (int i = 0; i < 8; ++i) kreg[i] = *(const GAS v4u*)(Kb + hm_off(row0 + 8 * i, b, h) + lane * 8);
#pragma unroll
        for (int j = 0; j < 8; ++j) { const int i = t + 256 * j, n = i >> 6, d = i & 63; const size_t o = ((size_t)(b * 32 + n) * 2) * 1024 + h * 64 + d; kmreg[j] = (KMP[o] + KMP[o + 1024]) * (1.0f / 256.0f); }
    };
    prefetch(own_of(0));
    const unsigned fro = (unsigned)(r32 * 128), swz = (unsigned)((r32 >> 1) & 7);
#pragma unroll 1
    for (int it = 0; it < 4; ++it) {
        const int own = own_of(it);
        LAS unsigned char* kmh = hb + (it & 1) * 8192; LAS unsigned char* kml = kmh + 4096;
#pragma unroll
        for (int j = 0; j < 8; ++j) { const int i = t + 256 * j, n = i >> 6, d = i & 63; const float x = kmreg[j];
            const unsigned xb = __builtin_bit_cast(unsigned, x), hb16 = (xb + 0x7fffu + ((xb >> 16) & 1u)) >> 16; const float xh = __builtin_bit_cast(float, hb16 << 16), xl = x - xh;
            const unsigned lb = __builtin_bit_cast(unsigned, xl), lb16 = (lb + 0x7fffu + ((lb >> 16) & 1u)) >> 16;
            const int pos = n * 128 + (((d >> 3) ^ ((n >> 1) & 7)) * 16) + (d & 7) * 2;
            *(LAS unsigned short*)(kmh + pos) = (unsigned short)hb16; *(LAS unsigned short*)(kml + pos) = (unsigned short)lb16; }
        { float k2 = 0.f;
#pragma unroll
          for (int i = 0; i < 8; ++i) { float r2 = 0.f;
#pragma unroll
              for (int j = 0; j < 4; ++j) { const float a = __builtin_bit_cast(float, kreg[i][j] << 16), c = __builtin_bit_cast(float, kreg[i][j] & 0xffff0000u); r2 += a * a + c * c; }
              r2 += shx(r2, 1, lane); r2 += shx(r2, 2, lane); r2 += shx(r2, 4, lane); k2 = fmaxf(k2, r2); }
          k2 = fmaxf(k2, shx(k2, 8, lane)); k2 = fmaxf(k2, shx(k2, 16, lane)); k2 = fmaxf(k2, shx(k2, 32, lane));
          if (lane == 0) kbw[(it & 1) * 4 + w4] = k2; }
        bf16x8 qc[2][4];
#pragma unroll
        for (int tq = 0; tq < 2; ++tq)
#pragma unroll
            for (int d0 = 0; d0 < 4; ++d0) qc[tq][d0] = qf[tq][d0];
        __syncthreads();
        if (it < 3) prefetch(own_of(it + 1));
        f32x16 acc[2]; acc[0] = f32x16{}; acc[1] = f32x16{};
#pragma unroll
        for (int d0 = 0; d0 < 4; ++d0) { const unsigned co = ((unsigned)(2 * d0 + hi) ^ swz) * 16;
            const bf16x8 ah = *(const LAS bf16x8*)(kmh + fro + co), al = *(const LAS bf16x8*)(kml + fro + co);
#pragma unroll
            for (int tq = 0; tq < 2; ++tq) { acc[tq] = __builtin_amdgcn_mfma_f32_32x32x16_bf16(ah, qc[tq][d0], acc[tq], 0, 0, 0); acc[tq] = __builtin_amdgcn_mfma_f32_32x32x16_bf16(al, qc[tq][d0], acc[tq], 0, 0, 0); } }
        Top3 R;
#pragma unroll
        for (int tq = 0; tq < 2; ++tq) { Top3 T{-INFINITY, -INFINITY, -INFINITY, -1, -1, -1};
#pragma unroll
            for (int r = 0; r < 16; ++r) { const int n = crow(r, hi); const float g = acc[tq][r]; top3_insert(T, n < own ? g : -INFINITY, n < own ? n : -1); }
            Top3 P; { auto x1 = __builtin_amdgcn_permlane32_swap(__float_as_uint(T.g1), __float_as_uint(T.g1), false, false); P.g1 = __uint_as_float(hi ? x1[0] : x1[1]);
                      auto x2 = __builtin_amdgcn_permlane32_swap(__float_as_uint(T.g2), __float_as_uint(T.g2), false, false); P.g2 = __uint_as_float(hi ? x2[0] : x2[1]);
                      auto x3 = __builtin_amdgcn_permlane32_swap(__float_as_uint(T.g3), __float_as_uint(T.g3), false, false); P.g3 = __uint_as_float(hi ? x3[0] : x3[1]);
                      auto y1 = __builtin_amdgcn_permlane32_swap((unsigned)T.i1, (unsigned)T.i1, false, false); P.i1 = (int)(hi ? y1[0] : y1[1]);
                      auto y2 = __builtin_amdgcn_permlane32_swap((unsigned)T.i2, (unsigned)T.i2, false, false); P.i2 = (int)(hi ? y2[0] : y2[1]);
                      auto y3 = __builtin_amdgcn_permlane32_swap((unsigned)T.i3, (unsigned)T.i3, false, false); P.i3 = (int)(hi ? y3[0] : y3[1]); }
            top3_insert_tie(T, P.g1, P.i1); top3_insert_tie(T, P.g2, P.i2); top3_insert_tie(T, P.g3, P.i3);
            if (tq == hi) R = T; }
        const int i1 = R.i1, i2 = R.i2, i3 = R.i3;
        unsigned rk1 = 0, rk2 = 0, rk3 = 0;
        for (int n = 0; n < own; ++n) { const bool h1 = i1 == n, h2 = i2 == n, h3 = i3 == n; const unsigned long long mm = __ballot(h1 || h2 || h3);
            const unsigned rank = __builtin_amdgcn_mbcnt_hi((unsigned)(mm >> 32), __builtin_amdgcn_mbcnt_lo((unsigned)mm, 0u));
            rk1 = h1 ? rank : rk1; rk2 = h2 ? rank : rk2; rk3 = h3 ? rank : rk3;
            if (lane == 0) cntw[w4 * 32 + n] = (unsigned)__popcll(mm); }
        __syncthreads();
#pragma unroll
        for (int sl = 0; sl < 3; ++sl) { const int n = sl == 0 ? i1 : sl == 1 ? i2 : i3; const unsigned rk = sl == 0 ? rk1 : sl == 1 ? rk2 : rk3;
            const int nn = n & 31; unsigned base = 0;
#pragma unroll
            for (int w = 0; w < 3; ++w) { const unsigned v = cntw[w * 32 + nn]; base += (w < w4) ? v : 0u; }
            if (n >= 0) SEG[(((size_t)bh * 32 + own) * 32 + n) * 256 + base + rk] = (unsigned short)(t | (sl << 8)); }
        if (t < own) { const unsigned c = cntw[t] + cntw[32 + t] + cntw[64 + t] + cntw[96 + t]; CNT[((size_t)bh * 32 + own) * 32 + t] = c; (void)__hip_atomic_fetch_add(TOT + bh * 31 + t, c, RLX_AGENT); }
        if (t == 0) KBM[bh * 32 + own] = fmaxf(fmaxf(kbw[(it & 1) * 4], kbw[(it & 1) * 4 + 1]), fmaxf(kbw[(it & 1) * 4 + 2], kbw[(it & 1) * 4 + 3]));
    }
    asm volatile("s_waitcnt vmcnt(0)" ::: "memory");
    __syncthreads();
}

struct GTile { unsigned info; bf16x8 qr[4]; };
struct GRun { int e, c0, c1; };
__device__ __forceinline__ void dma_kv(LAS unsigned char* kv, const GAS bf16* Kb, const GAS bf16* Vb, int b, int h, int n, int w, int lane) {
#pragma unroll
    for (int t = 0; t < 4; ++t) {
        const size_t kr = (size_t)b * SEQ + n * BLK + 64 * t + 8 * w + (lane >> 3), vr = (size_t)b * SEQ + n * BLK + 64 * t + 16 * (w & 3) + (lane >> 2);
        __builtin_amdgcn_global_load_lds((const GAS unsigned*)(Kb + hm_off(kr, b, h) + (((lane & 7) ^ ((4 * w + (lane >> 4)) & 7)) * 8)), (LAS unsigned*)(kv + L_K + t * 8192 + w * 1024), 16, 0, 0);
        __builtin_amdgcn_global_load_lds((const GAS unsigned*)(Vb + hm_off(kr, b, h) + ((((lane >> 2) & 1) ^ ((lane >> 4) & 1)) * 32) + (lane & 3) * 8), (LAS unsigned*)(kv + L_V + t * 8192 + w * 1024), 16, 0, 0);
    }
}
__device__ __forceinline__ void gather(Frame& F) {
    GAS unsigned char* ws = F.ws;
    const GAS bf16* Qb = (const GAS bf16*)(ws + WS_Q); const GAS bf16* Kb = (const GAS bf16*)(ws + WS_K); const GAS bf16* Vb = (const GAS bf16*)(ws + WS_V);
    const GAS unsigned short* SEG = (const GAS unsigned short*)(ws + WS_SEG); const GAS unsigned* CNT = (const GAS unsigned*)(ws + WS_CNT); const GAS unsigned* TOT = (const GAS unsigned*)(ws + WS_CTL) + CW_TOT;
    const GAS float* KBM = (const GAS float*)(ws + WS_KBM); GAS float* PL = (GAS float*)(ws + WS_PL);
    int tid = F.wave * 64 + lane_id(); asm volatile("" : "+v"(tid));
    const int lane = tid & 63, w = __builtin_amdgcn_readfirstlane(tid >> 6), r32 = lane & 31, hi = lane >> 5;
    LAS unsigned* pre = (LAS unsigned*)(F.lds + L_PRE);
    __syncthreads();
    if (w == 0) { unsigned loc = 0;
        for (int i = 0; i < 31; ++i) { const unsigned nc = (TOT[31 * lane + i] + 255u) >> 8; loc += nc + (nc ? 1u : 0u); }
        unsigned inc = loc;
#pragma unroll
        for (int o = 1; o < 64; o <<= 1) { const unsigned v = shup(inc, o, lane); if (lane >= o) inc += v; }
        unsigned run = inc - loc;
        for (int i = 0; i < 31; ++i) { pre[31 * lane + i] = run; const unsigned nc = (TOT[31 * lane + i] + 255u) >> 8; run += nc + (nc ? 1u : 0u); }
        if (lane == 63) pre[1984] = run; }
    __syncthreads();
    const int U = (int)pre[1984];
    int p = (int)(((long)F.vcu * U) / F.G); const int phi = (int)(((long)(F.vcu + 1) * U) / F.G);
    int e = 0; { int lo = 0, hi2 = 1984; while (hi2 - lo > 1) { const int mid = (lo + hi2) >> 1; if ((int)pre[mid] <= p) lo = mid; else hi2 = mid; } e = lo; }
    auto next_run = [&](GRun& R) -> bool {
        while (p < phi) {
            while (p >= (int)pre[e + 1]) ++e;
            const int k = p - (int)pre[e], nch = (int)pre[e + 1] - (int)pre[e] - 1;
            const int c0 = k > 0 ? k - 1 : 0; int c1 = phi - (int)pre[e] - 1; c1 = c1 < nch ? c1 : nch;
            p = (int)pre[e] + 1 + c1;
            if (c1 > c0) { R.e = e; R.c0 = c0; R.c1 = c1; return true; }
        }
        return false;
    };
    auto scan_cnt = [&](unsigned v) -> unsigned { unsigned inc = v;
#pragma unroll
        for (int o = 1; o < 32; o <<= 1) { const unsigned t2 = shup(inc, o, lane); if ((lane & 31) >= o) inc += t2; }
        return inc; };
    int cur_h = -1, cur_bh = -1, rb = 0; float kmax2 = 0.f, bmax = 0.f, rb31 = 0.f;
    GRun cur, nxt; bool hc = next_run(cur);
    unsigned cntN = 0, totN = 0, cumv = 0, tot = 0;
    if (hc) { const int bh = cur.e / 31, n = cur.e - bh * 31; dma_kv(F.lds, Kb, Vb, bh >> 4, bh & 15, n, w, lane);
        cntN = ((lane & 31) > n) ? CNT[((size_t)bh * 32 + (lane & 31)) * 32 + n] : 0u; totN = TOT[cur.e]; }
    GTile tcur, tnxt; unsigned ownB = 0, entB = 0xffffffffu; bool mine = false;
    auto fetch_ent = [&](int c, bool valid, int n, const GAS unsigned short* segb, unsigned cv, unsigned tt, unsigned& own_o) -> unsigned {
        const unsigned g0 = 256u * c + 32u * w, g = g0 + r32;
        const bool tile_ok = valid && g0 < tt;
        unsigned own = (unsigned)(n + 1), base = 0u;
        if (tile_ok) {
            int lo = n + 1, hi2 = 32;
            while (hi2 - lo > 1) { const int mid = (lo + hi2) >> 1; if (__builtin_amdgcn_readlane(cv, mid - 1) <= g0) lo = mid; else hi2 = mid; }
            own = (unsigned)lo; base = (lo == n + 1) ? 0u : __builtin_amdgcn_readlane(cv, lo - 1);
            for (int o = lo + 1; o < 32; ++o) { const unsigned s2 = __builtin_amdgcn_readlane(cv, o - 1); if (s2 > g0 + 31u) break; if (s2 <= g) { own = (unsigned)o; base = s2; } }
        }
        const bool lane_ok = tile_ok && g < tt;
        const unsigned idx = lane_ok ? (g - base) : 0u;
        const unsigned v = (unsigned)segb[(size_t)own * 32 * 256 + idx];
        own_o = own;
        return lane_ok ? v : 0xffffffffu;
    };
    auto make_tile = [&](unsigned ent, unsigned own, int b, int h, int n, GTile& T) {
        const bool act = ent != 0xffffffffu;
        const int tq = act ? (int)(own * BLK + (ent & 255u)) : SEQ - 1;
        T.info = (unsigned)tq | (act ? (((ent >> 8) & 3u) << 16) | (1u << 18) | ((own - n <= 4) ? (1u << 19) : 0u) : 0u);
        load_q_raw(T.qr, Qb, (size_t)b * SEQ + tq, b, h, hi);
    };
    auto start_run = [&](const GRun& R) {
        const int bh = R.e / 31, n = R.e - bh * 31; const GAS unsigned short* segb = SEG + ((size_t)bh * 32 * 32 + n) * 256;
        cumv = scan_cnt(cntN); tot = totN;
        mine = (unsigned)(256 * R.c0 + 32 * w) < tot;
        entB = 0xffffffffu; ownB = 0;
        if (mine) { unsigned ownA; const unsigned entA = fetch_ent(R.c0, true, n, segb, cumv, tot, ownA); make_tile(entA, ownA, bh >> 4, bh & 15, n, tcur);
            entB = fetch_ent(R.c0 + 1, R.c0 + 1 < R.c1, n, segb, cumv, tot, ownB); }
    };
    if (hc) start_run(cur);
    while (hc) {
        const bool hn = next_run(nxt);
        const int c0 = cur.c0, c1 = cur.c1, bh = cur.e / 31, n = cur.e - bh * 31, b = bh >> 4, h = bh & 15;
        const GAS unsigned short* segb = SEG + ((size_t)bh * 32 * 32 + n) * 256;
        LAS unsigned char* kv = F.lds + rb * 65536;
        __builtin_amdgcn_s_waitcnt(0x0F70);
        __syncthreads();
        if (hn) { const int bh2 = nxt.e / 31, n2 = nxt.e - bh2 * 31;
            cntN = ((lane & 31) > n2) ? CNT[((size_t)bh2 * 32 + (lane & 31)) * 32 + n2] : 0u; totN = TOT[nxt.e]; }
        if (bh != cur_bh) { head_bounds(KBM, F.rel_bias, bh, h, lane, kmax2, bmax); rb31 = F.rel_bias[31 * NH + h] * LOG2E; cur_bh = bh;
            if (h != cur_h) { build_lut(F.lds, F.rel_bias, h, tid); cur_h = h; __syncthreads(); } }
        const lds_cptr Kl = (lds_cptr)(kv + L_K), Vl = (lds_cptr)(kv + L_V); const int vrl = 4 * hi + ((lane & 15) >> 2); const unsigned vo0 = (unsigned)(vrl * 128 + ((vrl >> 1) & 1) * 64 + ((lane >> 4) & 1) * 32 + (lane & 3) * 8);
        if (mine) for (int c = c0; c < c1; ++c) {
            if ((unsigned)(256 * c + 32 * w) >= tot) break;
            make_tile(entB, ownB, b, h, n, tnxt);
            entB = fetch_ent(c + 2, c + 2 < c1, n, segb, cumv, tot, ownB);
            const unsigned info = tcur.info; const int tq = (int)(info & 0xffffu); const bool near = (info >> 19) & 1u;
            const float mref = ref_exponent(q_norm2(tcur.qr), kmax2, bmax);
            const bool anynear = __any(near);
            const int tqrel = near ? (tq - n * BLK) : 1755;
            LAS const float* lutp = (LAS const float*)(F.lds + L_LUT) + (2047 - tqrel + 4 * hi);
            f32x16 cinit; { const float cc = anynear ? -mref : (rb31 - mref);
#pragma unroll
                for (int r = 0; r < 16; ++r) cinit[r] = cc; }
            f32x16 o[2]; o[0] = f32x16{}; o[1] = f32x16{}; float l = 0.f;
            if (anynear) tile_math<true>(o, l, Kl, Vl, vo0, tcur.qr, cinit, lutp, r32, hi); else tile_math<false>(o, l, Kl, Vl, vo0, tcur.qr, cinit, lutp, r32, hi);
            l = swap_add(l);
            { const bool act = (info >> 18) & 1u; const int slot = (int)((info >> 16) & 3u);
              GAS bf16* dump = (GAS bf16*)(ws + WS_DUMP) + (size_t)F.vcu * 4096 + lane * 64;
              store_row(act ? po_row(ws, F.out, b, h, tq, slot) : dump - 32 * hi, o, 1.0f, hi, true);
              GAS float* plp = act ? PL + (((size_t)bh * SEQ + tq) * 3) + slot : (GAS float*)dump;
              *plp = l; }
            tcur = tnxt;
        }
        if (hn) { start_run(nxt);
            const int bh2 = nxt.e / 31, n2 = nxt.e - bh2 * 31; dma_kv(F.lds + (rb ^ 1) * 65536, Kb, Vb, bh2 >> 4, bh2 & 15, n2, w, lane); }
        cur = nxt; hc = hn; rb ^= 1;
    }
    asm volatile("s_waitcnt vmcnt(0)" ::: "memory");
    __syncthreads();
}

__device__ __forceinline__ void own_block(Frame& F) {
    GAS unsigned char* ws = F.ws;
    const GAS bf16* Qb = (const GAS bf16*)(ws + WS_Q); const GAS bf16* Kb = (const GAS bf16*)(ws + WS_K); const GAS bf16* Vb = (const GAS bf16*)(ws + WS_V); GAS bf16* Ob = (GAS bf16*)(ws + WS_O);
    const GAS float* KBM = (const GAS float*)(ws + WS_KBM); const GAS float* PL = (const GAS float*)(ws + WS_PL);
    int tid = F.wave * 64 + lane_id(); asm volatile("" : "+v"(tid));
    const int lane = tid & 63, w = __builtin_amdgcn_readfirstlane(tid >> 6), r32 = lane & 31, hi = lane >> 5;
    const int bh = F.vcu & 63, b = bh >> 4, h = bh & 15, own0 = F.vcu >> 6, nun = (NBLK - own0 + 3) / 4;
    __syncthreads();
    build_lut(F.lds, F.rel_bias, h, tid);
    float kmax2, bmax; head_bounds(KBM, F.rel_bias, bh, h, lane, kmax2, bmax);
    const int qrel = 32 * w + r32;
    LAS const float* lutp = (LAS const float*)(F.lds + L_LUT) + (2047 - qrel + 4 * hi);
    const int jd = w >> 1;
    bf16x8 qn[4];
    dma_kv(F.lds, Kb, Vb, b, h, own0, w, lane);
    load_q_raw(qn, Qb, (size_t)b * SEQ + own0 * BLK + qrel, b, h, hi);
    for (int i = 0; i < nun; ++i) {
        const int own = own0 + 4 * i; const size_t qrow = (size_t)b * SEQ + own * BLK + qrel;
        LAS unsigned char* kv = F.lds + (i & 1) * 65536;
        bf16x8 qr[4];
#pragma unroll
        for (int d0 = 0; d0 < 4; ++d0) qr[d0] = qn[d0];
        asm volatile("s_waitcnt vmcnt(0)" ::: "memory");
        __syncthreads();
        if (i + 1 < nun) { dma_kv(F.lds + ((i + 1) & 1) * 65536, Kb, Vb, b, h, own + 4, w, lane); load_q_raw(qn, Qb, qrow + 4 * BLK, b, h, hi); }
        const float mref = ref_exponent(q_norm2(qr), kmax2, bmax);
        f32x16 cinit;
#pragma unroll
        for (int r = 0; r < 16; ++r) cinit[r] = -mref;
        f32x16 o[2]; o[0] = f32x16{}; o[1] = f32x16{}; float l = 0.f;
        const lds_cptr Kl = (lds_cptr)(kv + L_K), Vl = (lds_cptr)(kv + L_V); const int vrl = 4 * hi + ((lane & 15) >> 2); const unsigned vo0 = (unsigned)(vrl * 128 + ((vrl >> 1) & 1) * 64 + ((lane >> 4) & 1) * 32 + (lane & 3) * 8);
        for (int j = 0; j <= jd; ++j) { f32x16 p0, p1; v4u pa[4];
            qk_tile(p0, p1, Kl + j * 8192, qr, cinit, r32, hi);
            if (j == jd) softmax_tile<true, true>(p0, p1, lutp, j, qrel, hi, l, pa); else softmax_tile<true, false>(p0, p1, lutp, j, qrel, hi, l, pa);
            pv_tile(o, Vl + j * 8192, vo0, pa); }
        l = swap_add(l);
        const int nsl = own < 3 ? own : 3; const int tq = own * BLK + qrel;
        for (int sl = 0; sl < nsl; ++sl) { add_row(o, po_row(ws, F.out, b, h, tq, sl), hi); l += PL[(((size_t)bh * SEQ + tq) * 3) + sl]; }
        store_row(Ob + qrow * D + h * 64, o, 1.0f / l, hi, true);
    }
    asm volatile("s_waitcnt vmcnt(0)" ::: "memory");
    __syncthreads();
}
}

__device__ __forceinline__ void final_norm(Frame& Fr) {
    struct { int lane, vcu, wave, G; const GAS float* norm_final; GAS float* out; } F{Fr.wave * 64 + lane_id(), Fr.vcu, Fr.wave, Fr.G, Fr.norm_final, Fr.out};
    asm volatile("" : "+v"(F.lane)); F.lane &= 63;
    const int gw = F.vcu * NWAVES + F.wave, NGW = F.G * NWAVES;
    f32x4 gam[4];
#pragma unroll
    for (int j = 0; j < 4; ++j) gam[j] = *(const GAS f32x4*)(F.norm_final + 4 * (F.lane + 64 * j));
    for (int row = gw; row < M; row += NGW) { GAS float* xr = F.out + (size_t)row * D; f32x4 v[4]; float ss = 0.f;
#pragma unroll
        for (int j = 0; j < 4; ++j) { v[j] = *(const GAS f32x4*)(xr + 4 * (F.lane + 64 * j)); ss += (v[j][0] * v[j][0] + v[j][1] * v[j][1]) + (v[j][2] * v[j][2] + v[j][3] * v[j][3]); }
#pragma unroll
        for (int o = 1; o < 64; o <<= 1) ss += shx(ss, o, F.lane);
        const float rstd = rsqrtf(ss * (1.0f / D) + EPS);
#pragma unroll
        for (int j = 0; j < 4; ++j) *(GAS f32x4*)(xr + 4 * (F.lane + 64 * j)) = v[j] * rstd * gam[j]; }
}

__global__ void __launch_bounds__(NWAVES * 64, 2) fwd_megakernel(Args args) {
    __shared__ __attribute__((aligned(16))) unsigned char lds[LDS_BYTES];
    Frame F;
    F.lds = (LAS unsigned char*)lds;
    F.tid = threadIdx.x; F.lane = F.tid & 63; F.wave = __builtin_amdgcn_readfirstlane(F.tid >> 6);
    F.G = gridDim.x; { const int bx = blockIdx.x; F.vcu = (F.G % 8 == 0) ? (bx % 8) * (F.G / 8) + bx / 8 : bx; }
    F.x = args.in[0]; F.c = args.in[1]; F.rel_bias = args.in[2]; F.w_mod = args.in[3]; F.b_mod = args.in[4]; F.norm_mix = args.in[5]; F.norm_mlp = args.in[6];
    F.w_pool = args.in[7]; F.pool_scale = args.in[8]; F.w_qkv = args.in[9]; F.w_o = args.in[10]; F.w_up = args.in[11]; F.w_down = args.in[12]; F.norm_final = args.in[13];
    F.out = args.out; F.ws = args.ws;
    volatile LAS unsigned* MISC = (volatile LAS unsigned*)(F.lds + MISC_OFF);
    for (int u = F.tid; u < (LDS_BYTES - LDSCTL_OFF) / 4; u += NWAVES * 64) ((LAS unsigned*)(F.lds + LDSCTL_OFF))[u] = 0u;
    __syncthreads();
    gu32* ctl = (gu32*)(F.ws + WS_CTL);
    XcdBarrier bar = xcd_barrier_post((GAS unsigned*)(ctl + CW_BAR), MISC + 8); bar.wave = F.wave;
    GAS unsigned char* ws = F.ws;
#define WSB(off) ((GAS bf16*)(ws + (off)))
#define WSF(off) ((GAS float*)(ws + (off)))

    p0_prologue(F);
    xcd_barrier(bar);
    p1_bias(F); p1_pool(F);
    xcd_barrier(bar);

    for (int ph = 0; ph < 10; ++ph) {
        asm volatile("" : "+s"(ws));
        const GAS float* MOD = WSF(WS_MOD); GAS float* SS = WSF(WS_SS);
        const int kind = (ph == 0 || ph == 2 || ph == 7) ? 0 : (ph == 1 || ph == 8) ? 1 : (ph == 3) ? 2 : (ph == 4) ? 3 : (ph == 5) ? 4 : (ph == 6) ? 5 : 7;
        if (kind == 0) {
            pg8::Gemm g; pg8::EpiRes E;
            if (ph == 0) { g = pg8::Gemm{WSB(WS_XNA), WSB(WS_WPOOL), M, D, 256, D, 256, 512};
                E = pg8::EpiRes{WSB(WS_XR), WSB(WS_XR), MOD + 2048, F.pool_scale, SS}; }
            else if (ph == 2) { g = pg8::Gemm{WSB(WS_HB), WSB(WS_WDN0), M, D, FF, 256, 0, 131072};
                E = pg8::EpiRes{WSB(WS_XR), WSB(WS_XR), MOD + 5120, nullptr, SS}; }
            else { g = pg8::Gemm{WSB(WS_O), WSB(WS_WO), M, D, D, D, 0, 512};
                E = pg8::EpiRes{WSB(WS_XR), WSB(WS_XR), MOD + 4 * 6144 + 2048, nullptr, SS}; }
            pg8::StaticOrder S; S.init(M, D, F.G, (int)blockIdx.x);
            pg8::gemm_phase<pg8::EpiRes, pg8::StaticOrder, true>(F.lds + RING_OFF, g, S, E, F.wave);
        } else if (kind == 1) {
            const pg8::Gemm g{WSB(WS_XR), WSB(ph == 1 ? WS_WSUP0 : WS_WSUP1), M, FF, D, 256, 0, 131072, (size_t)FF * D * 2};
            const pg8::EpiUp E{SS, WSF(ph == 1 ? WS_BIAS_UP0 : WS_BIAS_UP1), WSB(WS_HB), FF, F.lds, 0};
            pg8::StaticOrder S; S.init(M, FF, F.G, (int)blockIdx.x);
            pg8::gemm_phase<pg8::EpiUp, pg8::StaticOrder, true>(F.lds + RING_OFF, g, S, E, F.wave);
        } else if (kind == 2) {
            const pg8::Gemm g{WSB(WS_XR), (const GAS bf16*)((GAS unsigned char*)F.out + OUT_WSQKV), M, NQKV, D, 256, 0, 131072, (size_t)NQKV * D * 2};
            const pg8::EpiQKV E{SS, WSF(WS_BIAS_QKV), WSB(WS_Q), (size_t)(WS_K - WS_Q) / 2, WSF(WS_KMP), F.lds, 0};
            pg8::StaticOrder S; S.init(M, NQKV, F.G, (int)blockIdx.x);
            pg8::gemm_phase<pg8::EpiQKV, pg8::StaticOrder, true>(F.lds + RING_OFF, g, S, E, F.wave);
        } else if (kind == 3) { F.ws = ws; att::route(F);
        } else if (kind == 4) { F.ws = ws; att::gather(F);
        } else if (kind == 5) { F.ws = ws; att::own_block(F);
        } else {
            const pg8::Gemm g{WSB(WS_HB), WSB(WS_WDN1), M, D, FF, 256, 0, 131072};
            const pg8::EpiFinal E{WSB(WS_XR), F.out, MOD + 4 * 6144 + 5120, F.norm_final, SS, (GAS unsigned*)(ws + WS_CTL) + CW_FIN};
            pg8::StaticOrder S; S.init(M, D, F.G, (int)blockIdx.x);
            pg8::gemm_phase<pg8::EpiFinal, pg8::StaticOrder, true>(F.lds + RING_OFF, g, S, E, F.wave);
            break;
        }
        xcd_barrier(bar);
    }
}

extern "C" void kernel_launch(void* const* d_in, const int* in_sizes, int n_in, void* d_out, int out_size, void* d_ws, size_t ws_size, hipStream_t stream) {
    static int grid = 0;
    if (grid == 0) {
        if (n_in != 14 || in_sizes[0] != M * D || out_size != M * D || ws_size < WS_END) { fprintf(stderr, "kernel_launch: unexpected shapes / workspace (n_in %d, in0 %d, out %d, ws %zu)\n", n_in, n_in > 0 ? in_sizes[0] : -1, out_size, ws_size); grid = -1; return; }
        int dev = 0, cus = 0, per_cu = 0;
        if (hipGetDevice(&dev) != hipSuccess || hipDeviceGetAttribute(&cus, hipDeviceAttributeMultiprocessorCount, dev) != hipSuccess) { grid = -1; return; }
        if (hipOccupancyMaxActiveBlocksPerMultiprocessor(&per_cu, (const void*)fwd_megakernel, NWAVES * 64, 0) != hipSuccess || per_cu < 1) { fprintf(stderr, "kernel_launch: occupancy query says %d blocks per CU\n", per_cu); }
        (void)hipGetLastError();
        grid = cus;
    }
    if (grid < 0) return;
    if (hipMemsetAsync((char*)d_ws + WS_CTL, 0, CTL_ZERO_BYTES, stream) != hipSuccess) return;
    Args a{};
    for (int i = 0; i < 14; ++i) a.in[i] = (const GAS float*)d_in[i];
    a.out = (GAS float*)d_out; a.ws = (GAS unsigned char*)d_ws;
    hipLaunchKernelGGL(fwd_megakernel, dim3(grid), dim3(NWAVES * 64), 0, stream, a);
}
```

Baseline: 1.727 ms.

## Fold key-norm max into QKV epilogue, defer bias prep, add nontemporal memory hints

The per-block maximum key norm is now computed inside the QKV GEMM epilogue with atomic max into a control buffer. This removes the K reload and reduction from the routing phase. The bias/weight-scaling prologue is split so its QKV and layer-1 up-projection segments run after the down-projection GEMMs, overlapping them with other phases rather than the startup. Nontemporal loads and stores are added to several streaming accesses, partial-output stores and loads use a quad-lane transpose for contiguous rows, and the PL layout becomes slot-major. The changes risk atomic contention, extra epilogue ALU work, and a looser bound from the per-quadrant sum times 1.008.

```diff
diff --git a/kernel.hip b/kernel.hip
--- a/kernel.hip
+++ b/kernel.hip
@@ -164,7 +164,7 @@
                     for (int j = 0; j < 4; ++j) { v0[j] = fmaxf(v0[j], 0.f); v1[j] = fmaxf(v1[j], 0.f); }
                     v0 = v0 * v0; v1 = v1 * v1;
                     u32x4 w; w.x = cvt_pk_bf16(v0[0], v0[1]); w.y = cvt_pk_bf16(v0[2], v0[3]); w.z = cvt_pk_bf16(v1[0], v1[1]); w.w = cvt_pk_bf16(v1[2], v1[3]);
-                    *(PG8_GAS u32x4*)(O + ((size_t)(u.pm * 16 + u.pn) * 256 + (wr * 64 + fr + ai * HALF + m * 16)) * 256 + (wc * 32 + 8 * fq + bj * HALF)) = w; }
+                    __builtin_nontemporal_store(w, (PG8_GAS u32x4*)(O + ((size_t)(u.pm * 16 + u.pn) * 256 + (wr * 64 + fr + ai * HALF + m * 16)) * 256 + (wc * 32 + 8 * fq + bj * HALF))); }
         }
     }
 };
@@ -172,7 +172,7 @@
 struct EpiQKV {
     static constexpr bool PERM = true;
     static constexpr bool NEEDS_RSTD = true;
-    const PG8_GAS float* SS; const PG8_GAS float* bias; PG8_GAS bf16_t* Q; size_t split_stride; PG8_GAS float* KMP; PG8_LAS unsigned char* ldsb; int par;
+    const PG8_GAS float* SS; const PG8_GAS float* bias; PG8_GAS bf16_t* Q; size_t split_stride; PG8_GAS float* KMP; PG8_LAS unsigned char* ldsb; int par; PG8_GAS unsigned* KBH;
     __device__ __forceinline__ void operator()(f32x4 (&acc)[2][2][4][2], const Unit& u, int wr, int wc, int fr, int fq) const {
         const int b = u.pm >> 5, t = u.pn >> 2, colt = (u.pn & 3) * BM + wc * 32 + 8 * fq, colb = u.pn * BM + wc * 32 + 8 * fq, row0 = u.pm * BM + wr * 64 + fr;
         PG8_GAS bf16_t* base = Q + (size_t)t * split_stride; const float sc = (t == 0) ? C2_ : 1.0f;
@@ -184,11 +184,13 @@
 #pragma unroll
         for (int bj = 0; bj < 2; ++bj) {
             const f32x4 bv0 = *(const PG8_GAS f32x4*)(bias + (size_t)b * 3072 + colb + bj * HALF), bv1 = *(const PG8_GAS f32x4*)(bias + (size_t)b * 3072 + colb + bj * HALF + 4);
-            f32x4 cs0 = {0.f, 0.f, 0.f, 0.f}, cs1 = cs0;
+            f32x4 cs0 = {0.f, 0.f, 0.f, 0.f}, cs1 = cs0; float rmx = 0.f;
 #pragma unroll
             for (int ai = 0; ai < 2; ++ai)
 #pragma unroll
                 for (int m = 0; m < 4; ++m) { f32x4 v0 = acc[ai][bj][m][0] * rs[ai][m] + bv0, v1 = acc[ai][bj][m][1] * rs[ai][m] + bv1;
+                    if (t == 1) { const float r2 = (v0[0] * v0[0] + v0[1] * v0[1]) + (v0[2] * v0[2] + v0[3] * v0[3]) + (v1[0] * v1[0] + v1[1] * v1[1]) + (v1[2] * v1[2] + v1[3] * v1[3]);
+                        rmx = fmaxf(rmx, r2); }
                     cs0 += v0; cs1 += v1; v0 = v0 * sc; v1 = v1 * sc;
                     u32x4 w; w.x = cvt_pk_bf16(v0[0], v0[1]); w.y = cvt_pk_bf16(v0[2], v0[3]); w.z = cvt_pk_bf16(v1[0], v1[1]); w.w = cvt_pk_bf16(v1[2], v1[3]);
                     *(PG8_GAS u32x4*)(base + hm_off((size_t)(row0 + ai * HALF + m * 16), b, (colt + bj * HALF) >> 6) + ((colt + bj * HALF) & 63)) = w; }
@@ -198,6 +200,10 @@
 #pragma unroll
                     for (int j = 0; j < 4; ++j) { cs0[j] += shx(cs0[j], o, fq * 16 + fr); cs1[j] += shx(cs1[j], o, fq * 16 + fr); } }
                 if (fr == 0) { PG8_GAS float* kp = KMP + ((size_t)u.pm * 2 + wr) * 1024 + colt + bj * HALF; *(f32x4*)kp = cs0; *(PG8_GAS f32x4*)(kp + 4) = cs1; }
+#pragma unroll
+                for (int o = 1; o < 16; o <<= 1) rmx = fmaxf(rmx, shx(rmx, o, fq * 16 + fr));
+                if (fr == 0) { const int head = ((u.pn & 3) * BM + wc * 32 + bj * HALF) >> 6;
+                    (void)__hip_atomic_fetch_max(KBH + ((size_t)((b * 16 + head) * 32 + (u.pm & 31)) * 8 + (wc & 1) * 4 + fq), __builtin_bit_cast(unsigned, rmx), __ATOMIC_RELAXED, __HIP_MEMORY_SCOPE_AGENT); }
             }
         }
     }
@@ -330,6 +336,7 @@
 constexpr size_t WS_DUMP = 504 * MiB;
 constexpr size_t WS_END = 506 * MiB;
 constexpr int CW_BAR = 4096;
+constexpr int CW_KBH = 49152;
 constexpr int CW_FIN = 24576;
 constexpr int CW_TOT = 16384;
 
@@ -428,7 +435,7 @@
 __device__ __forceinline__ void tload(const TItem& I, f32x4 (&t)[8], int lane) {
     const int nblk = I.N / 32, kb = I.item / nblk, nb = I.item % nblk, k0 = 64 * kb, n0 = 32 * nb;
 #pragma unroll
-    for (int i = 0; i < 8; ++i) t[i] = *(const GAS f32x4*)(I.W + (size_t)(k0 + 8 * i + (lane >> 3)) * I.N + n0 + 4 * (lane & 7));
+    for (int i = 0; i < 8; ++i) t[i] = __builtin_nontemporal_load((const GAS f32x4*)(I.W + (size_t)(k0 + 8 * i + (lane >> 3)) * I.N + n0 + 4 * (lane & 7)));
 }
 __device__ __forceinline__ void tstore(const TItem& I, const f32x4 (&t)[8], LAS float* scr, int lane) {
     const int nblk = I.N / 32, kb = I.item / nblk, nb = I.item % nblk, k0 = 64 * kb, n0 = 32 * nb;
@@ -453,7 +460,7 @@
         f32x4 a0 = {0.f, 0.f, 0.f, 0.f}, a1 = a0, a2 = a0, a3 = a0;
         const GAS float* wb = F.w_mod + (size_t)l * 1024 * 6144 + j0 + 4 * c4;
 #pragma unroll
-        for (int it = 0; it < 32; ++it) { const int k = 32 * it + 4 * F.wave + sub; const f32x4 wv = *(const GAS f32x4*)(wb + (size_t)k * 6144);
+        for (int it = 0; it < 32; ++it) { const int k = 32 * it + 4 * F.wave + sub; const f32x4 wv = __builtin_nontemporal_load((const GAS f32x4*)(wb + (size_t)k * 6144));
             a0 += wv * cact[k]; a1 += wv * cact[1024 + k]; a2 += wv * cact[2048 + k]; a3 += wv * cact[3072 + k]; }
 #pragma unroll
         for (int j = 0; j < 4; ++j) { a0[j] += __shfl_xor(a0[j], 16); a0[j] += __shfl_xor(a0[j], 32); a1[j] += __shfl_xor(a1[j], 16); a1[j] += __shfl_xor(a1[j], 32);
@@ -493,11 +500,12 @@
         } }
 }
 
-__device__ __forceinline__ void p1_bias(Frame& F) {
+__device__ __forceinline__ void p1_bias(Frame& F, int seg_lo, int seg_hi) {
+    int lane = lane_id(); asm volatile("" : "+v"(lane));
     const int gw = F.vcu * NWAVES + F.wave, NGW = F.G * NWAVES;
     const GAS float* MOD = (const GAS float*)(F.ws + WS_MOD);
 #pragma unroll 1
-    for (int seg = 0; seg < 3; ++seg) {
+    for (int seg = seg_lo; seg < seg_hi; ++seg) {
         const GAS bf16* wt; const GAS float* sh; GAS float* dst; int N; GAS bf16* wsc; const GAS float* gam;
         if (seg == 0) { N = 4096; wt = (const GAS bf16*)(F.ws + WS_WUP0); sh = MOD + 3072; dst = (GAS float*)(F.ws + WS_BIAS_UP0); wsc = (GAS bf16*)(F.ws + WS_WSUP0); gam = F.norm_mlp; }
         else if (seg == 1) { N = 3072; wt = (const GAS bf16*)(F.ws + WS_WQKV); sh = MOD + 4 * 6144; dst = (GAS float*)(F.ws + WS_BIAS_QKV); wsc = (GAS bf16*)((GAS unsigned char*)F.out + OUT_WSQKV); gam = F.norm_mix + D; }
@@ -505,15 +513,15 @@
         int n = gw; if (n >= N) continue;
         float shv[4][16], gv[4][16];
 #pragma unroll
-        for (int b = 0; b < 4; ++b) { const GAS f32x4* sp = (const GAS f32x4*)(sh + b * 6144 + F.lane * 16); const GAS f32x4* cp = (const GAS f32x4*)(sh + 1024 + b * 6144 + F.lane * 16); const GAS f32x4* gp = (const GAS f32x4*)(gam + F.lane * 16);
+        for (int b = 0; b < 4; ++b) { const GAS f32x4* sp = (const GAS f32x4*)(sh + b * 6144 + lane * 16); const GAS f32x4* cp = (const GAS f32x4*)(sh + 1024 + b * 6144 + lane * 16); const GAS f32x4* gp = (const GAS f32x4*)(gam + lane * 16);
 #pragma unroll
             for (int j = 0; j < 4; ++j) { const f32x4 sv = sp[j], cv = cp[j], g4 = gp[j];
 #pragma unroll
                 for (int i = 0; i < 4; ++i) { shv[b][4 * j + i] = sv[i]; gv[b][4 * j + i] = g4[i] * (1.0f + cv[i]); } } }
-        v4u w0 = *(const GAS v4u*)(wt + (size_t)n * 1024 + F.lane * 16), w1 = *(const GAS v4u*)(wt + (size_t)n * 1024 + F.lane * 16 + 8);
+        v4u w0 = *(const GAS v4u*)(wt + (size_t)n * 1024 + lane * 16), w1 = *(const GAS v4u*)(wt + (size_t)n * 1024 + lane * 16 + 8);
         for (;;) {
             const int nn = n + NGW; const bool hn = nn < N; v4u x0 = w0, x1 = w1;
-            if (hn) { x0 = *(const GAS v4u*)(wt + (size_t)nn * 1024 + F.lane * 16); x1 = *(const GAS v4u*)(wt + (size_t)nn * 1024 + F.lane * 16 + 8); }
+            if (hn) { x0 = *(const GAS v4u*)(wt + (size_t)nn * 1024 + lane * 16); x1 = *(const GAS v4u*)(wt + (size_t)nn * 1024 + lane * 16 + 8); }
             float wf[16];
 #pragma unroll
             for (int j = 0; j < 4; ++j) { wf[2 * j] = __builtin_bit_cast(float, w0[j] << 16); wf[2 * j + 1] = __builtin_bit_cast(float, w0[j] & 0xffff0000u);
@@ -522,11 +530,12 @@
             for (int b = 0; b < 4; ++b) { float s = 0.f;
 #pragma unroll
                 for (int i = 0; i < 16; ++i) s += wf[i] * shv[b][i];
-                s = wave_sum(s); if (F.lane == 0) dst[b * N + n] = s;
+                s = wave_sum(s); if (lane == 0) dst[b * N + n] = s;
                 unsigned pk[8];
 #pragma unroll
                 for (int i = 0; i < 8; ++i) pk[i] = pg8::cvt_pk_bf16(wf[2 * i] * gv[b][2 * i], wf[2 * i + 1] * gv[b][2 * i + 1]);
-                GAS v4u* wp = (GAS v4u*)(wsc + ((size_t)b * N + n) * 1024 + F.lane * 16); wp[0] = (v4u){pk[0], pk[1], pk[2], pk[3]}; wp[1] = (v4u){pk[4], pk[5], pk[6], pk[7]}; }
+                GAS v4u* wp = (GAS v4u*)(wsc + ((size_t)b * N + n) * 1024 + lane * 16);
+                wp[0] = (v4u){pk[0], pk[1], pk[2], pk[3]}; wp[1] = (v4u){pk[4], pk[5], pk[6], pk[7]}; }
             if (!hn) break;
             w0 = x0; w1 = x1; n = nn;
         }
@@ -548,7 +557,7 @@
 #pragma unroll
         for (int rr = 0; rr < 2; ++rr)
 #pragma unroll
-            for (int j = 0; j < 4; ++j) v[rr][j] = *(const GAS f32x4*)(xb + (size_t)(s0 + 16 * st + 2 * F.wave + rr) * D + 256 * j);
+            for (int j = 0; j < 4; ++j) v[rr][j] = __builtin_nontemporal_load((const GAS f32x4*)(xb + (size_t)(s0 + 16 * st + 2 * F.wave + rr) * D + 256 * j));
         for (; st < 8; ++st) {
             if (st >= 0) {
 #pragma unroll
@@ -570,7 +579,7 @@
 #pragma unroll
                 for (int rr = 0; rr < 2; ++rr)
 #pragma unroll
-                    for (int j = 0; j < 4; ++j) v[rr][j] = *(const GAS f32x4*)(xb + (size_t)(s0 + 16 * (st + 1) + 2 * F.wave + rr) * D + 256 * j); }
+                    for (int j = 0; j < 4; ++j) v[rr][j] = __builtin_nontemporal_load((const GAS f32x4*)(xb + (size_t)(s0 + 16 * (st + 1) + 2 * F.wave + rr) * D + 256 * j)); }
             __syncthreads();
             if (st >= 0) {
                 const int sA = s0 + 16 * st + 8 * rh;
@@ -743,26 +752,56 @@
 
 __device__ __forceinline__ float ref_exponent(float q2, float kmax2, float bmax) { return __builtin_sqrtf(q2 * kmax2) * 1.002f + bmax + 0.01f; }
 __device__ __forceinline__ void head_bounds(const GAS float* KBM, const GAS float* rel_bias, int bh, int h, int lane, float& kmax2, float& bmax) {
-    float k = KBM[bh * 32 + (lane & 31)], bb = rel_bias[(lane & 31) * NH + h] * LOG2E;
+    const GAS f32x4* kq = (const GAS f32x4*)(KBM + (bh * 32 + (lane & 31)) * 8); const f32x4 ka = kq[0], kc = kq[1];
+    float k = (((ka[0] + ka[1]) + (ka[2] + ka[3])) + ((kc[0] + kc[1]) + (kc[2] + kc[3]))) * 1.008f, bb = rel_bias[(lane & 31) * NH + h] * LOG2E;
 #pragma unroll
     for (int o = 1; o < 32; o <<= 1) { k = fmaxf(k, shx(k, o, lane)); bb = fmaxf(bb, shx(bb, o, lane)); }
     kmax2 = k; bmax = bb;
 }
-__device__ __forceinline__ void store_row(GAS bf16* rowp, const f32x16* o, float scale, int hi, bool act) {
+template <int CTRL> __device__ __forceinline__ unsigned dpp_q(unsigned v) { return (unsigned)__builtin_amdgcn_update_dpp(0, (int)v, CTRL, 0xf, 0xf, true); }
+__device__ __forceinline__ void quad_transpose(v4u* p, int j) {
+    const bool jh = (j >> 1) & 1, jl = j & 1;
+    v4u a[4];
+#pragma unroll
+    for (int k = 0; k < 4; ++k)
+#pragma unroll
+        for (int e = 0; e < 4; ++e) { const unsigned t = dpp_q<0x4E>(p[k ^ 2][e]); a[k][e] = (jh == (bool)((k >> 1) & 1)) ? p[k][e] : t; }
+#pragma unroll
+    for (int k = 0; k < 4; ++k)
+#pragma unroll
+        for (int e = 0; e < 4; ++e) { const unsigned t = dpp_q<0xB1>(a[k ^ 1][e]); p[k][e] = (jl == (bool)(k & 1)) ? a[k][e] : t; }
+}
+template <int K> __device__ __forceinline__ GAS bf16* quad_ptr(const GAS bf16* rowp) {
+    const unsigned long long a = (unsigned long long)(size_t)rowp;
+    const unsigned lo = dpp_q<85 * K>((unsigned)a), hi = dpp_q<85 * K>((unsigned)(a >> 32));
+    return (GAS bf16*)(size_t)(((unsigned long long)hi << 32) | lo);
+}
+template <bool NT = false>
+__device__ __forceinline__ void store_row(GAS bf16* rowp, const f32x16* o, float scale, int hi, int lane) {
     unsigned w0[8], w1[8];
 #pragma unroll
     for (int k = 0; k < 4; ++k) { w0[2 * k] = cvtpk(o[0][4 * k] * scale, o[0][4 * k + 1] * scale); w0[2 * k + 1] = cvtpk(o[0][4 * k + 2] * scale, o[0][4 * k + 3] * scale);
         w1[2 * k] = cvtpk(o[1][4 * k] * scale, o[1][4 * k + 1] * scale); w1[2 * k + 1] = cvtpk(o[1][4 * k + 2] * scale, o[1][4 * k + 3] * scale); }
 #pragma unroll
     for (int i = 0; i < 8; ++i) { auto r = __builtin_amdgcn_permlane32_swap(w0[i], w1[i], false, false); w0[i] = r[0]; w1[i] = r[1]; }
-    if (act) {
-#pragma unroll
-        for (int k = 0; k < 4; ++k) *(GAS v4u*)(rowp + 32 * hi + 8 * k) = (v4u){w0[2 * k], w0[2 * k + 1], w1[2 * k], w1[2 * k + 1]}; }
-}
-__device__ __forceinline__ void add_row(f32x16* o, const GAS bf16* rowp, int hi) {
-    v4u v[4];
-#pragma unroll
-    for (int k = 0; k < 4; ++k) v[k] = *(const GAS v4u*)(rowp + 32 * hi + 8 * k);
+    v4u p[4];
+#pragma unroll
+    for (int k = 0; k < 4; ++k) p[k] = (v4u){w0[2 * k], w0[2 * k + 1], w1[2 * k], w1[2 * k + 1]};
+    const int j = lane & 3;
+    quad_transpose(p, j);
+    GAS v4u* d0 = (GAS v4u*)(quad_ptr<0>(rowp) + 32 * hi + 8 * j); GAS v4u* d1 = (GAS v4u*)(quad_ptr<1>(rowp) + 32 * hi + 8 * j);
+    GAS v4u* d2 = (GAS v4u*)(quad_ptr<2>(rowp) + 32 * hi + 8 * j); GAS v4u* d3 = (GAS v4u*)(quad_ptr<3>(rowp) + 32 * hi + 8 * j);
+    if (NT) { __builtin_nontemporal_store(p[0], d0); __builtin_nontemporal_store(p[1], d1); __builtin_nontemporal_store(p[2], d2); __builtin_nontemporal_store(p[3], d3); }
+    else { *d0 = p[0]; *d1 = p[1]; *d2 = p[2]; *d3 = p[3]; }
+}
+template <bool NT = false>
+__device__ __forceinline__ void add_row(f32x16* o, const GAS bf16* rowp, int hi, int lane) {
+    v4u v[4]; const int j = lane & 3;
+    const GAS v4u* s0 = (const GAS v4u*)(quad_ptr<0>(rowp) + 32 * hi + 8 * j); const GAS v4u* s1 = (const GAS v4u*)(quad_ptr<1>(rowp) + 32 * hi + 8 * j);
+    const GAS v4u* s2 = (const GAS v4u*)(quad_ptr<2>(rowp) + 32 * hi + 8 * j); const GAS v4u* s3 = (const GAS v4u*)(quad_ptr<3>(rowp) + 32 * hi + 8 * j);
+    if (NT) { v[0] = __builtin_nontemporal_load(s0); v[1] = __builtin_nontemporal_load(s1); v[2] = __builtin_nontemporal_load(s2); v[3] = __builtin_nontemporal_load(s3); }
+    else { v[0] = *s0; v[1] = *s1; v[2] = *s2; v[3] = *s3; }
+    quad_transpose(v, j);
 #pragma unroll
     for (int k = 0; k < 4; ++k) { auto r0 = __builtin_amdgcn_permlane32_swap(v[k][0], v[k][2], false, false); auto r1 = __builtin_amdgcn_permlane32_swap(v[k][1], v[k][3], false, false);
         o[0][4 * k] += __builtin_bit_cast(float, r0[0] << 16); o[0][4 * k + 1] += __builtin_bit_cast(float, r0[0] & 0xffff0000u);
@@ -797,7 +836,6 @@
     const GAS bf16* Qb = (const GAS bf16*)(ws + WS_Q); const GAS bf16* Kb = (const GAS bf16*)(ws + WS_K);
     const GAS float* KMP = (const GAS float*)(ws + WS_KMP);
     GAS unsigned short* SEG = (GAS unsigned short*)(ws + WS_SEG); GAS unsigned* CNT = (GAS unsigned*)(ws + WS_CNT); GAS unsigned* TOT = (GAS unsigned*)(ws + WS_CTL) + CW_TOT;
-    GAS float* KBM = (GAS float*)(ws + WS_KBM);
     int tid = F.wave * 64 + lane_id(); asm volatile("" : "+v"(tid));
     const int hf = tid >> 8, t = tid & 255, lane = tid & 63, w4 = __builtin_amdgcn_readfirstlane((tid >> 6) & 3), r32 = lane & 31, hi = lane >> 5;
     constexpr int HS = 20480;
@@ -806,15 +844,13 @@
     LAS float* kbw = (LAS float*)(hb + 16384 + 512);
     const int ua = (F.vcu * 2 + hf) >> 6, bh = (F.vcu * 2 + hf) & 63, b = bh >> 4, h = bh & 15;
     auto own_of = [&](int it) -> int { return it == 0 ? ua : it == 1 ? 31 - ua : it == 2 ? 8 + ua : 23 - ua; };
-    v4u kreg[8]; float kmreg[8]; bf16x8 qf[2][4];
+    float kmreg[8]; bf16x8 qf[2][4];
     auto prefetch = [&](int own) {
         const size_t row0 = (size_t)b * SEQ + own * BLK + 64 * w4;
 #pragma unroll
         for (int tq = 0; tq < 2; ++tq)
 #pragma unroll
             for (int d0 = 0; d0 < 4; ++d0) qf[tq][d0] = __builtin_bit_cast(bf16x8, *(const GAS v4u*)(Qb + hm_off(row0 + 32 * tq + r32, b, h) + d0 * 16 + hi * 8));
-#pragma unroll
-        for (int i = 0; i < 8; ++i) kreg[i] = *(const GAS v4u*)(Kb + hm_off(row0 + 8 * i, b, h) + lane * 8);
 #pragma unroll
         for (int j = 0; j < 8; ++j) { const int i = t + 256 * j, n = i >> 6, d = i & 63; const size_t o = ((size_t)(b * 32 + n) * 2) * 1024 + h * 64 + d; kmreg[j] = (KMP[o] + KMP[o + 1024]) * (1.0f / 256.0f); }
     };
@@ -830,14 +866,6 @@
             const unsigned lb = __builtin_bit_cast(unsigned, xl), lb16 = (lb + 0x7fffu + ((lb >> 16) & 1u)) >> 16;
             const int pos = n * 128 + (((d >> 3) ^ ((n >> 1) & 7)) * 16) + (d & 7) * 2;
             *(LAS unsigned short*)(kmh + pos) = (unsigned short)hb16; *(LAS unsigned short*)(kml + pos) = (unsigned short)lb16; }
-        { float k2 = 0.f;
-#pragma unroll
-          for (int i = 0; i < 8; ++i) { float r2 = 0.f;
-#pragma unroll
-              for (int j = 0; j < 4; ++j) { const float a = __builtin_bit_cast(float, kreg[i][j] << 16), c = __builtin_bit_cast(float, kreg[i][j] & 0xffff0000u); r2 += a * a + c * c; }
-              r2 += shx(r2, 1, lane); r2 += shx(r2, 2, lane); r2 += shx(r2, 4, lane); k2 = fmaxf(k2, r2); }
-          k2 = fmaxf(k2, shx(k2, 8, lane)); k2 = fmaxf(k2, shx(k2, 16, lane)); k2 = fmaxf(k2, shx(k2, 32, lane));
-          if (lane == 0) kbw[(it & 1) * 4 + w4] = k2; }
         bf16x8 qc[2][4];
 #pragma unroll
         for (int tq = 0; tq < 2; ++tq)
@@ -878,7 +906,6 @@
             for (int w = 0; w < 3; ++w) { const unsigned v = cntw[w * 32 + nn]; base += (w < w4) ? v : 0u; }
             if (n >= 0) SEG[(((size_t)bh * 32 + own) * 32 + n) * 256 + base + rk] = (unsigned short)(t | (sl << 8)); }
         if (t < own) { const unsigned c = cntw[t] + cntw[32 + t] + cntw[64 + t] + cntw[96 + t]; CNT[((size_t)bh * 32 + own) * 32 + t] = c; (void)__hip_atomic_fetch_add(TOT + bh * 31 + t, c, RLX_AGENT); }
-        if (t == 0) KBM[bh * 32 + own] = fmaxf(fmaxf(kbw[(it & 1) * 4], kbw[(it & 1) * 4 + 1]), fmaxf(kbw[(it & 1) * 4 + 2], kbw[(it & 1) * 4 + 3]));
     }
     asm volatile("s_waitcnt vmcnt(0)" ::: "memory");
     __syncthreads();
@@ -886,19 +913,20 @@
 
 struct GTile { unsigned info; bf16x8 qr[4]; };
 struct GRun { int e, c0, c1; };
+template <int AUX = 0>
 __device__ __forceinline__ void dma_kv(LAS unsigned char* kv, const GAS bf16* Kb, const GAS bf16* Vb, int b, int h, int n, int w, int lane) {
 #pragma unroll
     for (int t = 0; t < 4; ++t) {
         const size_t kr = (size_t)b * SEQ + n * BLK + 64 * t + 8 * w + (lane >> 3), vr = (size_t)b * SEQ + n * BLK + 64 * t + 16 * (w & 3) + (lane >> 2);
-        __builtin_amdgcn_global_load_lds((const GAS unsigned*)(Kb + hm_off(kr, b, h) + (((lane & 7) ^ ((4 * w + (lane >> 4)) & 7)) * 8)), (LAS unsigned*)(kv + L_K + t * 8192 + w * 1024), 16, 0, 0);
-        __builtin_amdgcn_global_load_lds((const GAS unsigned*)(Vb + hm_off(kr, b, h) + ((((lane >> 2) & 1) ^ ((lane >> 4) & 1)) * 32) + (lane & 3) * 8), (LAS unsigned*)(kv + L_V + t * 8192 + w * 1024), 16, 0, 0);
+        __builtin_amdgcn_global_load_lds((const GAS unsigned*)(Kb + hm_off(kr, b, h) + (((lane & 7) ^ ((4 * w + (lane >> 4)) & 7)) * 8)), (LAS unsigned*)(kv + L_K + t * 8192 + w * 1024), 16, 0, AUX);
+        __builtin_amdgcn_global_load_lds((const GAS unsigned*)(Vb + hm_off(kr, b, h) + ((((lane >> 2) & 1) ^ ((lane >> 4) & 1)) * 32) + (lane & 3) * 8), (LAS unsigned*)(kv + L_V + t * 8192 + w * 1024), 16, 0, AUX);
     }
 }
 __device__ __forceinline__ void gather(Frame& F) {
     GAS unsigned char* ws = F.ws;
     const GAS bf16* Qb = (const GAS bf16*)(ws + WS_Q); const GAS bf16* Kb = (const GAS bf16*)(ws + WS_K); const GAS bf16* Vb = (const GAS bf16*)(ws + WS_V);
     const GAS unsigned short* SEG = (const GAS unsigned short*)(ws + WS_SEG); const GAS unsigned* CNT = (const GAS unsigned*)(ws + WS_CNT); const GAS unsigned* TOT = (const GAS unsigned*)(ws + WS_CTL) + CW_TOT;
-    const GAS float* KBM = (const GAS float*)(ws + WS_KBM); GAS float* PL = (GAS float*)(ws + WS_PL);
+    const GAS float* KBM = (const GAS float*)(ws + WS_CTL) + CW_KBH; GAS float* PL = (GAS float*)(ws + WS_PL);
     int tid = F.wave * 64 + lane_id(); asm volatile("" : "+v"(tid));
     const int lane = tid & 63, w = __builtin_amdgcn_readfirstlane(tid >> 6), r32 = lane & 31, hi = lane >> 5;
     LAS unsigned* pre = (LAS unsigned*)(F.lds + L_PRE);
@@ -995,8 +1023,8 @@
             l = swap_add(l);
             { const bool act = (info >> 18) & 1u; const int slot = (int)((info >> 16) & 3u);
               GAS bf16* dump = (GAS bf16*)(ws + WS_DUMP) + (size_t)F.vcu * 4096 + lane * 64;
-              store_row(act ? po_row(ws, F.out, b, h, tq, slot) : dump - 32 * hi, o, 1.0f, hi, true);
-              GAS float* plp = act ? PL + (((size_t)bh * SEQ + tq) * 3) + slot : (GAS float*)dump;
+              store_row<true>(act ? po_row(ws, F.out, b, h, tq, slot) : dump - 32 * hi, o, 1.0f, hi, lane);
+              GAS float* plp = act ? PL + ((size_t)(bh * 3 + slot) * SEQ + tq) : (GAS float*)dump;
               *plp = l; }
             tcur = tnxt;
         }
@@ -1011,7 +1039,7 @@
 __device__ __forceinline__ void own_block(Frame& F) {
     GAS unsigned char* ws = F.ws;
     const GAS bf16* Qb = (const GAS bf16*)(ws + WS_Q); const GAS bf16* Kb = (const GAS bf16*)(ws + WS_K); const GAS bf16* Vb = (const GAS bf16*)(ws + WS_V); GAS bf16* Ob = (GAS bf16*)(ws + WS_O);
-    const GAS float* KBM = (const GAS float*)(ws + WS_KBM); const GAS float* PL = (const GAS float*)(ws + WS_PL);
+    const GAS float* KBM = (const GAS float*)(ws + WS_CTL) + CW_KBH; const GAS float* PL = (const GAS float*)(ws + WS_PL);
     int tid = F.wave * 64 + lane_id(); asm volatile("" : "+v"(tid));
     const int lane = tid & 63, w = __builtin_amdgcn_readfirstlane(tid >> 6), r32 = lane & 31, hi = lane >> 5;
     const int bh = F.vcu & 63, b = bh >> 4, h = bh & 15, own0 = F.vcu >> 6, nun = (NBLK - own0 + 3) / 4;
@@ -1022,7 +1050,7 @@
     LAS const float* lutp = (LAS const float*)(F.lds + L_LUT) + (2047 - qrel + 4 * hi);
     const int jd = w >> 1;
     bf16x8 qn[4];
-    dma_kv(F.lds, Kb, Vb, b, h, own0, w, lane);
+    dma_kv<2>(F.lds, Kb, Vb, b, h, own0, w, lane);
     load_q_raw(qn, Qb, (size_t)b * SEQ + own0 * BLK + qrel, b, h, hi);
     for (int i = 0; i < nun; ++i) {
         const int own = own0 + 4 * i; const size_t qrow = (size_t)b * SEQ + own * BLK + qrel;
@@ -1032,7 +1060,7 @@
         for (int d0 = 0; d0 < 4; ++d0) qr[d0] = qn[d0];
         asm volatile("s_waitcnt vmcnt(0)" ::: "memory");
         __syncthreads();
-        if (i + 1 < nun) { dma_kv(F.lds + ((i + 1) & 1) * 65536, Kb, Vb, b, h, own + 4, w, lane); load_q_raw(qn, Qb, qrow + 4 * BLK, b, h, hi); }
+        if (i + 1 < nun) { dma_kv<2>(F.lds + ((i + 1) & 1) * 65536, Kb, Vb, b, h, own + 4, w, lane); load_q_raw(qn, Qb, qrow + 4 * BLK, b, h, hi); }
         const float mref = ref_exponent(q_norm2(qr), kmax2, bmax);
         f32x16 cinit;
 #pragma unroll
@@ -1045,8 +1073,8 @@
             pv_tile(o, Vl + j * 8192, vo0, pa); }
         l = swap_add(l);
         const int nsl = own < 3 ? own : 3; const int tq = own * BLK + qrel;
-        for (int sl = 0; sl < nsl; ++sl) { add_row(o, po_row(ws, F.out, b, h, tq, sl), hi); l += PL[(((size_t)bh * SEQ + tq) * 3) + sl]; }
-        store_row(Ob + qrow * D + h * 64, o, 1.0f / l, hi, true);
+        for (int sl = 0; sl < nsl; ++sl) { add_row<true>(o, po_row(ws, F.out, b, h, tq, sl), hi, lane); l += PL[(size_t)(bh * 3 + sl) * SEQ + tq]; }
+        store_row<false>(Ob + qrow * D + h * 64, o, 1.0f / l, hi, lane);
     }
     asm volatile("s_waitcnt vmcnt(0)" ::: "memory");
     __syncthreads();
@@ -1090,7 +1118,7 @@
 
     p0_prologue(F);
     xcd_barrier(bar);
-    p1_bias(F); p1_pool(F);
+    p1_pool(F); p1_bias(F, 0, 1);
     xcd_barrier(bar);
 
     for (int ph = 0; ph < 10; ++ph) {
@@ -1107,6 +1135,7 @@
                 E = pg8::EpiRes{WSB(WS_XR), WSB(WS_XR), MOD + 4 * 6144 + 2048, nullptr, SS}; }
             pg8::StaticOrder S; S.init(M, D, F.G, (int)blockIdx.x);
             pg8::gemm_phase<pg8::EpiRes, pg8::StaticOrder, true>(F.lds + RING_OFF, g, S, E, F.wave);
+            if (ph == 2) { F.ws = ws; p1_bias(F, 1, 2); } else if (ph == 7) { F.ws = ws; p1_bias(F, 2, 3); }
         } else if (kind == 1) {
             const pg8::Gemm g{WSB(WS_XR), WSB(ph == 1 ? WS_WSUP0 : WS_WSUP1), M, FF, D, 256, 0, 131072, (size_t)FF * D * 2};
             const pg8::EpiUp E{SS, WSF(ph == 1 ? WS_BIAS_UP0 : WS_BIAS_UP1), WSB(WS_HB), FF, F.lds, 0};
@@ -1114,7 +1143,7 @@
             pg8::gemm_phase<pg8::EpiUp, pg8::StaticOrder, true>(F.lds + RING_OFF, g, S, E, F.wave);
         } else if (kind == 2) {
             const pg8::Gemm g{WSB(WS_XR), (const GAS bf16*)((GAS unsigned char*)F.out + OUT_WSQKV), M, NQKV, D, 256, 0, 131072, (size_t)NQKV * D * 2};
-            const pg8::EpiQKV E{SS, WSF(WS_BIAS_QKV), WSB(WS_Q), (size_t)(WS_K - WS_Q) / 2, WSF(WS_KMP), F.lds, 0};
+            const pg8::EpiQKV E{SS, WSF(WS_BIAS_QKV), WSB(WS_Q), (size_t)(WS_K - WS_Q) / 2, WSF(WS_KMP), F.lds, 0, (GAS unsigned*)(ws + WS_CTL) + CW_KBH};
             pg8::StaticOrder S; S.init(M, NQKV, F.G, (int)blockIdx.x);
             pg8::gemm_phase<pg8::EpiQKV, pg8::StaticOrder, true>(F.lds + RING_OFF, g, S, E, F.wave);
         } else if (kind == 3) { F.ws = ws; att::route(F);
```

Result: faster. 1.616 ms (median of 2 runs) (-6.4%).
